# Optimization experiments

Hardware: AMD Instinct MI355X
Metric: run time of the kernel (lower is better)

## Reference

```python
"""Hybrid diffusion / flow-matching backbone trunk over latent tokens with an un-noised context prefix.

Inputs:
  x      (BATCH, SEQ, D_MODEL)      noisy latent tokens, flattened grid (row = t // GRID_W, col = t % GRID_W)
  c      (BATCH, D_MODEL)           per-sample conditioning vector (timestep + pooled condition)
  ctx    (BATCH, CTX_LEN, D_MODEL)  context tokens (no grid, no position)
  c_ctx  (D_MODEL,)                 learned modulation vector used for context tokens instead of c
  plus stacked per-layer weights (leading axis = layer index within its parity class).
Output: (BATCH, SEQ, D_MODEL) latent stream after DEPTH layers and a final RMSNorm.

Layer 2j   : half SwiGLU -> [bidirectional chunkwise mLSTM heads | chunked spatial-gating MLP groups] -> half SwiGLU
Layer 2j+1 : half SwiGLU -> windowed grouped-query attention with sink logits and 2-D axial rotary -> half SwiGLU
Context tokens share all weights, are modulated by c_ctx and only read context tokens; latent tokens read
context + latent (mLSTM scans start from the final context state of the same direction; attention latent
queries see their window plus all context keys in one softmax).
"""
import jax, jax.numpy as jnp
from jax import lax

D_MODEL = 1024
BATCH = 8
SEQ = 2048
DEPTH = 2

CTX_LEN = 256
GRID_W = 64
N_MOD = 9
D_FF = 2816
EPS = 1e-6
A_HEADS = 4
A_HEAD_DIM = 128
A_WIDTH = A_HEADS * A_HEAD_DIM
MLSTM_CHUNK = 128
CONV_W = 3
B_GROUPS = 4
B_GROUP_DIM = 128
B_WIDTH = B_GROUPS * B_GROUP_DIM
SGU_CHUNK = 128
EVEN_IN = 4 * A_WIDTH + 4 * A_HEADS + 2 * B_WIDTH
EVEN_MIX = A_WIDTH + B_WIDTH
C_HEADS = 16
C_KV_HEADS = 4
C_GROUP = C_HEADS // C_KV_HEADS
C_HEAD_DIM = 64
WINDOW = 128
ATTN_BLOCK = 128
ODD_QKV = (C_HEADS + 2 * C_KV_HEADS) * C_HEAD_DIM
ROPE_BASE = 10000.0
N_EVEN = (DEPTH + 1) // 2
N_ODD = DEPTH // 2


f32 = jnp.float32


def _rms_norm(t):
    tf = t.astype(f32)
    return (tf * lax.rsqrt(jnp.mean(tf * tf, axis=-1, keepdims=True) + EPS)).astype(t.dtype)


def _modulation(s, w, b):
    m = s @ w + b
    return m.reshape(s.shape[0], N_MOD, 1, D_MODEL)


def _modulate(h, shift, scale):
    return _rms_norm(h) * (1.0 + scale) + shift


def _swiglu(h, w_in, w_out):
    g, u = jnp.split(h @ w_in, 2, axis=-1)
    return (jax.nn.silu(g) * u) @ w_out


def _axial_rope_tables(T):
    rows = T // GRID_W
    row, col = jnp.meshgrid(jnp.arange(rows), jnp.arange(GRID_W), indexing='ij')
    n_freq = C_HEAD_DIM // 4
    inv = ROPE_BASE ** (-jnp.arange(n_freq, dtype=f32) / n_freq)
    ang = jnp.concatenate([row.reshape(-1, 1).astype(f32) * inv,
                           col.reshape(-1, 1).astype(f32) * inv], axis=-1)
    return jnp.cos(ang), jnp.sin(ang)


def _apply_rope(t, cos, sin):
    x1, x2 = t[..., 0::2], t[..., 1::2]
    cs = cos[None, :, None, :].astype(t.dtype)
    sn = sin[None, :, None, :].astype(t.dtype)
    return jnp.stack([x1 * cs - x2 * sn, x1 * sn + x2 * cs], axis=-1).reshape(t.shape)


def _centred_depthwise_conv(x, w):
    C = x.shape[-1]
    return lax.conv_general_dilated(x, w[:, None, :].astype(x.dtype), window_strides=(1,),
                                    padding=[(CONV_W // 2, CONV_W // 2)],
                                    dimension_numbers=('NWC', 'WIO', 'NWC'),
                                    feature_group_count=C)


def _zero_state(B_):
    return (jnp.zeros((B_, A_HEADS, A_HEAD_DIM, A_HEAD_DIM), f32),
            jnp.zeros((B_, A_HEADS, A_HEAD_DIM), f32),
            jnp.zeros((B_, A_HEADS), f32))


def _mlstm_chunkwise(q, k, v, ig, lf, state):
    '''Stabilised mLSTM in chunkwise-parallel form.
    q, k, v (B, H, T, d) float32 (k pre-scaled by d^-0.5); ig = input-gate pre-activation (B, H, T);
    lf = log forget gate (B, H, T); state = (C (B,H,d,d), n (B,H,d), m (B,H)) with true state = exp(m) * (C, n).
    h_t = (C_t q_t) / max(|n_t . q_t|, 1), evaluated with the running-max stabiliser.'''
    B_, H, T, d = q.shape
    L = MLSTM_CHUNK
    N = T // L
    q = q.reshape(B_, H, N, L, d)
    k = k.reshape(B_, H, N, L, d)
    v = v.reshape(B_, H, N, L, d)
    ig = ig.reshape(B_, H, N, L)
    b = jnp.cumsum(lf.reshape(B_, H, N, L), axis=-1)
    g = b[..., -1]
    a = g[..., None] - b + ig
    m_loc = jnp.max(a, axis=-1)
    w = jnp.exp(a - m_loc[..., None])
    C_loc = jnp.einsum('bhnl,bhnld,bhnle->bhnde', w, k, v)
    n_loc = jnp.einsum('bhnl,bhnld->bhnd', w, k)

    def step(carry, xs):
        C, n, m = carry
        g_j, m_loc_j, C_loc_j, n_loc_j = xs
        m_new = jnp.maximum(g_j + m, m_loc_j)
        dec = jnp.exp(g_j + m - m_new)
        add = jnp.exp(m_loc_j - m_new)
        C_new = dec[..., None, None] * C + add[..., None, None] * C_loc_j
        n_new = dec[..., None] * n + add[..., None] * n_loc_j
        return (C_new, n_new, m_new), (C, n, m)

    xs = (jnp.moveaxis(g, 2, 0), jnp.moveaxis(m_loc, 2, 0),
          jnp.moveaxis(C_loc, 2, 0), jnp.moveaxis(n_loc, 2, 0))
    final, (C_prev, n_prev, m_prev) = lax.scan(step, state, xs)
    C_prev = jnp.moveaxis(C_prev, 0, 2)
    n_prev = jnp.moveaxis(n_prev, 0, 2)
    m_prev = jnp.moveaxis(m_prev, 0, 2)

    e = b + m_prev[..., None]
    tril = jnp.tril(jnp.ones((L, L), dtype=bool))
    Dm = jnp.where(tril, b[..., :, None] - b[..., None, :] + ig[..., None, :], -jnp.inf)
    m_t = jnp.maximum(e, jnp.max(Dm, axis=-1))
    S = jnp.einsum('bhntd,bhnsd->bhnts', q, k) * jnp.exp(Dm - m_t[..., None])
    inter = jnp.exp(e - m_t)
    num = (jnp.einsum('bhnts,bhnse->bhnte', S, v)
           + inter[..., None] * jnp.einsum('bhntd,bhnde->bhnte', q, C_prev))
    den = jnp.sum(S, axis=-1) + inter * jnp.einsum('bhntd,bhnd->bhnt', q, n_prev)
    h = num / jnp.maximum(jnp.abs(den), jnp.exp(-m_t))[..., None]
    return h.reshape(B_, H, T, d), final


def _flip(ts):
    return tuple(jnp.flip(t, axis=2) for t in ts)


def _even_stream_inputs(n, w_in, conv_w, gate_b):
    B_, T, _ = n.shape
    p = n @ w_in
    qk, v, o, gates, uv = jnp.split(
        p, [2 * A_WIDTH, 3 * A_WIDTH, 4 * A_WIDTH, 4 * A_WIDTH + 4 * A_HEADS], axis=-1)
    q, k = jnp.split(jax.nn.silu(_centred_depthwise_conv(qk, conv_w)), 2, axis=-1)

    def heads(t):
        return t.reshape(B_, T, A_HEADS, A_HEAD_DIM).transpose(0, 2, 1, 3).astype(f32)

    q, k, v = heads(q), heads(k) * (A_HEAD_DIM ** -0.5), heads(v)
    gt = (gates.astype(f32) + gate_b.reshape(-1).astype(f32)).reshape(B_, T, 4, A_HEADS).transpose(2, 0, 3, 1)
    fwd = (gt[0], jax.nn.log_sigmoid(gt[1]))
    bwd = (gt[2], jax.nn.log_sigmoid(gt[3]))
    return (q, k, v), fwd, bwd, o, uv


def _spatial_gating(uv, norm_g, ws, sb):
    u, v = jnp.split(jax.nn.gelu(uv), 2, axis=-1)
    v = _rms_norm(v) * norm_g
    B_, T, _ = v.shape
    vb = v.reshape(B_, T // SGU_CHUNK, SGU_CHUNK, B_GROUPS, B_GROUP_DIM)
    mixed = jnp.einsum('gpq,bnqgc->bnpgc', ws, vb) + sb.T[:, :, None]
    return u * mixed.reshape(B_, T, B_WIDTH)


def _even_output(hsum, o, uv, mnorm, sgu_g, ws, sb, w_out):
    B_, H, T, d = hsum.shape
    hn = hsum * lax.rsqrt(jnp.mean(hsum * hsum, axis=-1, keepdims=True) + EPS) * mnorm[None, :, None, :].astype(f32)
    h_a = jax.nn.sigmoid(o) * hn.transpose(0, 2, 1, 3).reshape(B_, T, A_WIDTH).astype(o.dtype)
    h_b = _spatial_gating(uv, sgu_g, ws, sb)
    return jnp.concatenate([h_a, h_b], axis=-1) @ w_out


def _even_mixer(nx, nc, w_in, w_out, conv_w, gate_b, mnorm, sgu_g, ws, sb, need_ctx):
    qkv_c, fw_c, bw_c, o_c, uv_c = _even_stream_inputs(nc, w_in, conv_w, gate_b)
    qkv_x, fw_x, bw_x, o_x, uv_x = _even_stream_inputs(nx, w_in, conv_w, gate_b)
    zero = _zero_state(nx.shape[0])
    hc_f, st_f = _mlstm_chunkwise(*qkv_c, *fw_c, zero)
    hc_b, st_b = _mlstm_chunkwise(*_flip(qkv_c), *_flip(bw_c), zero)
    hx_f, _ = _mlstm_chunkwise(*qkv_x, *fw_x, st_f)
    hx_b, _ = _mlstm_chunkwise(*_flip(qkv_x), *_flip(bw_x), st_b)
    yx = _even_output(hx_f + jnp.flip(hx_b, axis=2), o_x, uv_x, mnorm, sgu_g, ws, sb, w_out)
    yc = None
    if need_ctx:
        yc = _even_output(hc_f + jnp.flip(hc_b, axis=2), o_c, uv_c, mnorm, sgu_g, ws, sb, w_out)
    return yx, yc


def _softmax_with_sink(sink, *scores):
    ref = scores[0]
    s0 = jnp.broadcast_to(sink[None, :, :, None, None].astype(f32), ref.shape[:-1] + (1,))
    p = jax.nn.softmax(jnp.concatenate([s0] + [s.astype(f32) for s in scores], axis=-1), axis=-1)
    parts = []
    off = 1
    for s in scores:
        parts.append(p[..., off:off + s.shape[-1]])
        off += s.shape[-1]
    return parts


def _window_attention(q, k, v, kc, vc, sink):
    B_, T, _, _ = q.shape
    nb = T // ATTN_BLOCK
    scale = C_HEAD_DIM ** -0.5
    qb = (q * scale).reshape(B_, nb, ATTN_BLOCK, C_KV_HEADS, C_GROUP, C_HEAD_DIM).transpose(1, 0, 2, 3, 4, 5)
    pad = ((0, 0), (ATTN_BLOCK, ATTN_BLOCK), (0, 0), (0, 0))
    kp, vp = jnp.pad(k, pad), jnp.pad(v, pad)
    offs = jnp.arange(ATTN_BLOCK)
    band_offs = jnp.arange(3 * ATTN_BLOCK) - ATTN_BLOCK

    def block(args):
        qj, j = args
        start = j * ATTN_BLOCK
        kj = lax.dynamic_slice_in_dim(kp, start, 3 * ATTN_BLOCK, axis=1)
        vj = lax.dynamic_slice_in_dim(vp, start, 3 * ATTN_BLOCK, axis=1)
        qpos = start + offs
        kpos = start + band_offs
        valid = (jnp.abs(qpos[:, None] - kpos[None, :]) <= WINDOW) & (kpos[None, :] >= 0) & (kpos[None, :] < T)
        s_band = jnp.where(valid, jnp.einsum('bqhgd,bkhd->bhgqk', qj, kj).astype(f32), -jnp.inf)
        s_ctx = jnp.einsum('bqhgd,bkhd->bhgqk', qj, kc)
        p_ctx, p_band = _softmax_with_sink(sink, s_ctx, s_band)
        return (jnp.einsum('bhgqk,bkhd->bqhgd', p_ctx.astype(vc.dtype), vc)
                + jnp.einsum('bhgqk,bkhd->bqhgd', p_band.astype(vj.dtype), vj))

    out = lax.map(block, (qb, jnp.arange(nb)))
    return out.transpose(1, 0, 2, 3, 4, 5).reshape(B_, T, C_HEADS * C_HEAD_DIM)


def _context_attention(qc, kc, vc, sink):
    B_, Tc = qc.shape[:2]
    q = (qc * (C_HEAD_DIM ** -0.5)).reshape(B_, Tc, C_KV_HEADS, C_GROUP, C_HEAD_DIM)
    (p,) = _softmax_with_sink(sink, jnp.einsum('bqhgd,bkhd->bhgqk', q, kc))
    return jnp.einsum('bhgqk,bkhd->bqhgd', p.astype(vc.dtype), vc).reshape(B_, Tc, C_HEADS * C_HEAD_DIM)


def _odd_mixer(nx, nc, w_qkv, w_out, sink, cos, sin, need_ctx):
    B_, T, _ = nx.shape
    Tc = nc.shape[1]
    qdim = C_HEADS * C_HEAD_DIM
    kvdim = C_KV_HEADS * C_HEAD_DIM
    q, k, v = jnp.split(nx @ w_qkv, [qdim, qdim + kvdim], axis=-1)
    q = _apply_rope(q.reshape(B_, T, C_HEADS, C_HEAD_DIM), cos, sin)
    k = _apply_rope(k.reshape(B_, T, C_KV_HEADS, C_HEAD_DIM), cos, sin)
    v = v.reshape(B_, T, C_KV_HEADS, C_HEAD_DIM)
    kc, vc = jnp.split(nc @ w_qkv[:, qdim:], 2, axis=-1)
    kc = kc.reshape(B_, Tc, C_KV_HEADS, C_HEAD_DIM)
    vc = vc.reshape(B_, Tc, C_KV_HEADS, C_HEAD_DIM)
    sink = sink.reshape(C_KV_HEADS, C_GROUP)
    yx = _window_attention(q, k, v, kc, vc, sink) @ w_out
    yc = None
    if need_ctx:
        qc = (nc @ w_qkv[:, :qdim]).reshape(B_, Tc, C_HEADS, C_HEAD_DIM)
        yc = _context_attention(qc, kc, vc, sink) @ w_out
    return yx, yc


def setup_inputs(seed: int = 0) -> dict:
    key = jax.random.key(seed)
    ks = jax.random.split(key, 20)
    D = D_MODEL

    def nrm(k, shape, scale):
        return jax.random.normal(k, shape, jnp.float32) * scale

    is_forget = jnp.array([0.0, 1.0, 0.0, 1.0], jnp.float32)[:, None]
    forget_lin = jnp.linspace(3.0, 6.0, A_HEADS, dtype=jnp.float32)[None, :]
    return {
        'x': nrm(ks[0], (BATCH, SEQ, D), 1.0),
        'c': nrm(ks[1], (BATCH, D), 1.0),
        'ctx': nrm(ks[2], (BATCH, CTX_LEN, D), 1.0),
        'c_ctx': nrm(ks[3], (D,), 1.0),
        'ada_w': nrm(ks[4], (DEPTH, D, N_MOD * D), 0.5 * D ** -0.5),
        'ada_b': nrm(ks[5], (DEPTH, N_MOD * D), 0.02),
        'ffn_w_in': nrm(ks[6], (DEPTH, 2, D, 2 * D_FF), D ** -0.5),
        'ffn_w_out': nrm(ks[7], (DEPTH, 2, D_FF, D), D_FF ** -0.5),
        'even_w_in': nrm(ks[8], (N_EVEN, D, EVEN_IN), D ** -0.5),
        'even_w_out': nrm(ks[9], (N_EVEN, EVEN_MIX, D), EVEN_MIX ** -0.5),
        'mlstm_conv': nrm(ks[10], (N_EVEN, CONV_W, 2 * A_WIDTH), CONV_W ** -0.5),
        'mlstm_gate_b': is_forget * forget_lin + nrm(ks[11], (N_EVEN, 4, A_HEADS), 0.1),
        'mlstm_norm': 1.0 + nrm(ks[12], (N_EVEN, A_HEADS, A_HEAD_DIM), 0.05),
        'sgu_norm': 1.0 + nrm(ks[13], (N_EVEN, B_WIDTH), 0.05),
        'sgu_ws': nrm(ks[14], (N_EVEN, B_GROUPS, SGU_CHUNK, SGU_CHUNK), SGU_CHUNK ** -0.5),
        'sgu_b': 1.0 + nrm(ks[15], (N_EVEN, B_GROUPS, SGU_CHUNK), 0.1),
        'odd_w_qkv': nrm(ks[16], (N_ODD, D, ODD_QKV), D ** -0.5),
        'odd_w_out': nrm(ks[17], (N_ODD, C_HEADS * C_HEAD_DIM, D), (C_HEADS * C_HEAD_DIM) ** -0.5),
        'attn_sink': nrm(ks[18], (N_ODD, C_HEADS), 0.5),
        'final_norm': 1.0 + nrm(ks[19], (D,), 0.05),
    }


def reference(x, c, ctx, c_ctx, ada_w, ada_b, ffn_w_in, ffn_w_out, even_w_in, even_w_out,
              mlstm_conv, mlstm_gate_b, mlstm_norm, sgu_norm, sgu_ws, sgu_b,
              odd_w_qkv, odd_w_out, attn_sink, final_norm):
    cos, sin = _axial_rope_tables(x.shape[1])
    sc = jax.nn.silu(c)
    scc = jax.nn.silu(c_ctx)[None]
    h, hc = x, ctx
    for layer in range(DEPTH):
        last = layer == DEPTH - 1
        mod = _modulation(sc, ada_w[layer], ada_b[layer])
        modc = _modulation(scc, ada_w[layer], ada_b[layer])
        h = h + 0.5 * mod[:, 2] * _swiglu(_modulate(h, mod[:, 0], mod[:, 1]),
                                          ffn_w_in[layer, 0], ffn_w_out[layer, 0])
        hc = hc + 0.5 * modc[:, 2] * _swiglu(_modulate(hc, modc[:, 0], modc[:, 1]),
                                             ffn_w_in[layer, 0], ffn_w_out[layer, 0])
        nx = _modulate(h, mod[:, 3], mod[:, 4])
        nc = _modulate(hc, modc[:, 3], modc[:, 4])
        if layer % 2 == 0:
            e = layer // 2
            yx, yc = _even_mixer(nx, nc, even_w_in[e], even_w_out[e], mlstm_conv[e], mlstm_gate_b[e],
                                 mlstm_norm[e], sgu_norm[e], sgu_ws[e], sgu_b[e], not last)
        else:
            o = layer // 2
            yx, yc = _odd_mixer(nx, nc, odd_w_qkv[o], odd_w_out[o], attn_sink[o], cos, sin, not last)
        h = h + mod[:, 5] * yx
        h = h + 0.5 * mod[:, 8] * _swiglu(_modulate(h, mod[:, 6], mod[:, 7]),
                                          ffn_w_in[layer, 1], ffn_w_out[layer, 1])
        if not last:
            hc = hc + modc[:, 5] * yc
            hc = hc + 0.5 * modc[:, 8] * _swiglu(_modulate(hc, modc[:, 6], modc[:, 7]),
                                                 ffn_w_in[layer, 1], ffn_w_out[layer, 1])
    return _rms_norm(h) * final_norm
```

## Files before the change

kernel.hip:

```cpp
#include <hip/hip_runtime.h>
#include <hip/hip_cooperative_groups.h>
#include <cstdio>
#include <cstdint>
namespace cg = cooperative_groups;
namespace pg8 {
#define PG8_LAS __attribute__((address_space(3)))
typedef unsigned short bf16_t;
typedef short bf16x8 __attribute__((ext_vector_type(8)));
typedef float f32x4 __attribute__((ext_vector_type(4)));
typedef unsigned u32x4 __attribute__((ext_vector_type(4)));
constexpr int BM = 256, BK = 64, HALF = 128, HTB = HALF * BK * 2  , STAGE_BYTES = 8 * HTB, NXCD = 8, WGM = 8;

__host__ __device__ __forceinline__ int lds_byte(int r, int c) { const int st = (r >> 4) * 2 + (c >> 5), rr = r & 15, cc = c & 31, ob = rr * 64 + cc * 2; return st * 1024 + (ob ^ (((ob >> 9) & 1) << 5)); }
__host__ __device__ __forceinline__ void stage_rc(int b, int& R, int& C) { const int st = b / 1024, sb = b % 1024, swz = sb ^ (((sb >> 9) & 1) << 5); R = (st >> 1) * 16 + swz / 64; C = (st & 1) * 32 + (swz % 64) / 2; }
__host__ __device__ __forceinline__ int perm32(int rho) { const int n = rho >> 4, i = rho & 15; return 8 * (i >> 2) + 4 * n + (i & 3); }

struct Unit { int pm, pn; };
struct Gemm { const bf16_t* A; const bf16_t* Bt; int M, N, K; };

struct StaticOrder {
    int nM, nN, nwg, G, c;
    __host__ __device__ void init(int M, int N, int G_, int c_) { nM = M / BM; nN = N / BM; nwg = nM * nN; G = G_; c = c_; }
    __host__ __device__ bool next(int i, Unit& u) const {
        const long L = (long)i * G + c; if (L >= nwg) return false;
        int wgid = (int)L; { const int q = nwg / NXCD, r = nwg % NXCD, xcd = wgid % NXCD, off = wgid / NXCD; wgid = (xcd < r ? xcd * (q + 1) : r * (q + 1) + (xcd - r) * q) + off; }
        const int nig = WGM * nN, gid = wgid / nig, fm = gid * WGM, gsz = (nM - fm) < WGM ? (nM - fm) : WGM;
        u.pm = fm + ((wgid % nig) % gsz); u.pn = (wgid % nig) / gsz; return true;
    }
    __device__ __forceinline__ void a_ready(const Unit&) const {}
    __device__ __forceinline__ void done(const Unit&) const {}
};

__device__ __forceinline__ unsigned cvt_pk_bf16(float lo, float hi) { unsigned r; asm volatile("v_cvt_pk_bf16_f32 %0, %1, %2" : "=v"(r) : "v"(lo), "v"(hi)); return r; }
typedef float f32x2 __attribute__((ext_vector_type(2)));
template <class Epi, class Sched, bool ALIGN_EPI = false, bool SP2 = false>
__device__ __forceinline__ void gemm_phase(PG8_LAS unsigned char* lds, const Gemm g, const Sched& S, const Epi& E) {
    int tid_ = threadIdx.x; asm volatile("" : "+v"(tid_)); const int tid = tid_, wid = __builtin_amdgcn_readfirstlane(tid >> 6), lane = tid & 63, wr = wid >> 2, wc = wid & 3, fr = lane & 15, fq = lane >> 4;
    const int K = g.K, nt = K / BK;
    unsigned voffA[2], voffB[2];
#pragma unroll
    for (int i = 0; i < 2; ++i) { int R, C; stage_rc(tid * 16 + i * 8192, R, C); const int Rb = Epi::PERM ? ((R & ~31) + perm32(R & 31)) : R;
        voffA[i] = (unsigned)(R * K + C) * 2u; voffB[i] = (unsigned)(Rb * K + C) * 2u; }
    const size_t kstep = (size_t)(BK * 2);
    const size_t hstep = (size_t)HALF * K * 2;
    const size_t tstep = 2 * hstep;
    const unsigned ldsw = (unsigned)wid * 1024u;
    const int aoff = lds_byte(wr * 64 + fr, fq * 8), boff = lds_byte(wc * 32 + fr, fq * 8);
#define PG8_SA(b, h) (((b) * 2 + (h)) * HTB)
#define PG8_SB(b, h) ((4 + (b) * 2 + (h)) * HTB)
#define PG8_STAGE(bufoff, gbase, voff) do { _Pragma("unroll") for (int _i = 0; _i < 2; ++_i) \
        __builtin_amdgcn_global_load_lds((const unsigned*)((const char*)(gbase) + (voff)[_i]), (PG8_LAS unsigned*)(lds + (bufoff) + ldsw + _i * 8192), 16, 0, 0); } while (0)
#define PG8_LDA(dst, b, h) do { _Pragma("unroll") for (int m = 0; m < 4; ++m) _Pragma("unroll") for (int k = 0; k < 2; ++k) dst[m][k] = *(const PG8_LAS bf16x8*)(lds + PG8_SA(b, h) + aoff + m * 2048 + k * 1024); } while (0)
#define PG8_LDB(dst, b, h) do { _Pragma("unroll") for (int n = 0; n < 2; ++n) _Pragma("unroll") for (int k = 0; k < 2; ++k) dst[n][k] = *(const PG8_LAS bf16x8*)(lds + PG8_SB(b, h) + boff + n * 2048 + k * 1024); } while (0)
#define PG8_MMA(ai, bj, At, Bt) do { __builtin_amdgcn_s_setprio(1); _Pragma("unroll") for (int m = 0; m < 4; ++m) _Pragma("unroll") for (int n = 0; n < 2; ++n) _Pragma("unroll") for (int k = 0; k < 2; ++k) \
        acc[ai][bj][m][n] = __builtin_amdgcn_mfma_f32_16x16x32_bf16(Bt[n][k], At[m][k], acc[ai][bj][m][n], 0, 0, 0); __builtin_amdgcn_s_setprio(0); } while (0)
#define PG8_WAIT_V(n) asm volatile("s_waitcnt vmcnt(" #n ")" ::: "memory")
#define PG8_WAIT_L(n) asm volatile("s_waitcnt lgkmcnt(" #n ")" ::: "memory")
#define PG8_BAR __builtin_amdgcn_s_barrier()
#define PG8_SCHED __builtin_amdgcn_sched_barrier(0)
    Unit cur, nxt; int ui = 0;
    if (!S.next(0, cur)) return;
    f32x4 acc[2][2][4][2];
#pragma unroll
    for (int a = 0; a < 2; ++a)
#pragma unroll
        for (int b = 0; b < 2; ++b)
#pragma unroll
            for (int m = 0; m < 4; ++m)
#pragma unroll
                for (int n = 0; n < 2; ++n) acc[a][b][m][n] = (f32x4){0.f, 0.f, 0.f, 0.f};
    bf16x8 At[4][2], B0[2][2], B1[2][2];
    const char* cA = (const char*)g.A + (size_t)cur.pm * tstep; const char* cB = (const char*)g.Bt + (size_t)cur.pn * tstep;
    S.a_ready(cur);
    if constexpr (SP2) {
        PG8_STAGE(PG8_SB(0, 0), cB, voffB); PG8_STAGE(PG8_SB(0, 1), cB + hstep, voffB); PG8_STAGE(PG8_SA(0, 0), cA, voffA); PG8_STAGE(PG8_SA(0, 1), cA + hstep, voffA);
        if (wr == 1) PG8_BAR;
        PG8_WAIT_V(2); PG8_BAR;
        PG8_STAGE(PG8_SB(1, 0), cB + kstep, voffB); PG8_STAGE(PG8_SA(1, 0), cA + kstep, voffA); PG8_STAGE(PG8_SB(1, 1), cB + hstep + kstep, voffB);
        PG8_WAIT_V(6); PG8_BAR;
    } else {
        PG8_STAGE(PG8_SB(0, 0), cB, voffB); PG8_STAGE(PG8_SA(0, 0), cA, voffA); PG8_STAGE(PG8_SB(0, 1), cB + hstep, voffB); PG8_STAGE(PG8_SA(0, 1), cA + hstep, voffA);
        if (wr == 1) PG8_BAR;
        PG8_WAIT_V(4); PG8_BAR;
        PG8_STAGE(PG8_SB(1, 0), cB + kstep, voffB); PG8_STAGE(PG8_SA(1, 0), cA + kstep, voffA); PG8_STAGE(PG8_SB(1, 1), cB + hstep + kstep, voffB);
        PG8_WAIT_V(6); PG8_BAR;
    }
    for (;;) {
        const bool has_next = S.next(ui + 1, nxt);
        const char* nA = has_next ? (const char*)g.A + (size_t)nxt.pm * tstep : cA; const char* nB = has_next ? (const char*)g.Bt + (size_t)nxt.pn * tstep : cB;
        for (int t = 0; t < nt; t += 2) {
            const bool last = (t == nt - 2);
            const char* a1 = cA + (size_t)(t + 1) * kstep;
            const char* a2 = last ? nA : cA + (size_t)(t + 2) * kstep; const char* b2 = last ? nB : cB + (size_t)(t + 2) * kstep;
            const char* a3 = a2 + kstep; const char* b3 = b2 + kstep;
            if (last && has_next) S.a_ready(nxt);
            if constexpr (SP2) {
            PG8_LDB(B0, 0, 0); PG8_LDB(B1, 0, 1); PG8_SCHED; PG8_LDA(At, 0, 0); PG8_STAGE(PG8_SA(1, 1), a1 + hstep, voffA);
            PG8_WAIT_V(8); PG8_WAIT_L(0); PG8_BAR; PG8_MMA(0, 0, At, B0); PG8_MMA(0, 1, At, B1); PG8_BAR; PG8_SCHED;
            PG8_LDA(At, 0, 1); PG8_STAGE(PG8_SB(0, 0), b2, voffB); PG8_STAGE(PG8_SB(0, 1), b2 + hstep, voffB); PG8_STAGE(PG8_SA(0, 0), a2, voffA);
            PG8_WAIT_V(8); PG8_WAIT_L(0); PG8_BAR; PG8_MMA(1, 0, At, B0); PG8_MMA(1, 1, At, B1); PG8_BAR; PG8_SCHED;
            PG8_LDB(B0, 1, 0); PG8_LDB(B1, 1, 1); PG8_SCHED; PG8_LDA(At, 1, 0); PG8_STAGE(PG8_SA(0, 1), a2 + hstep, voffA);
            PG8_WAIT_V(8); PG8_WAIT_L(0); PG8_BAR; PG8_MMA(0, 0, At, B0); PG8_MMA(0, 1, At, B1); PG8_BAR; PG8_SCHED;
            PG8_LDA(At, 1, 1); PG8_STAGE(PG8_SB(1, 0), b3, voffB); PG8_STAGE(PG8_SB(1, 1), b3 + hstep, voffB); PG8_STAGE(PG8_SA(1, 0), a3, voffA);
            PG8_WAIT_V(8); PG8_WAIT_L(0); PG8_BAR; PG8_MMA(1, 0, At, B0); PG8_MMA(1, 1, At, B1); PG8_BAR; PG8_SCHED;
            } else {
            PG8_LDB(B0, 0, 0); PG8_SCHED; PG8_LDA(At, 0, 0); PG8_STAGE(PG8_SA(1, 1), a1 + hstep, voffA);
            PG8_WAIT_L(8); PG8_BAR; PG8_WAIT_L(0); PG8_MMA(0, 0, At, B0); PG8_BAR; PG8_SCHED;
            PG8_LDB(B1, 0, 1); PG8_STAGE(PG8_SB(0, 0), b2, voffB);
            PG8_BAR; PG8_WAIT_L(0); PG8_MMA(0, 1, At, B1); PG8_BAR;
            PG8_LDA(At, 0, 1); PG8_STAGE(PG8_SA(0, 0), a2, voffA);
            PG8_BAR; PG8_WAIT_L(0); PG8_MMA(1, 0, At, B0); PG8_BAR; PG8_SCHED;
            PG8_STAGE(PG8_SB(0, 1), b2 + hstep, voffB);
            PG8_WAIT_V(6); PG8_BAR; PG8_MMA(1, 1, At, B1); PG8_BAR;
            PG8_LDB(B0, 1, 0); PG8_SCHED; PG8_LDA(At, 1, 0); PG8_STAGE(PG8_SA(0, 1), a2 + hstep, voffA);
            PG8_WAIT_L(8); PG8_BAR; PG8_WAIT_L(0); PG8_MMA(0, 0, At, B0); PG8_BAR; PG8_SCHED;
            PG8_LDB(B1, 1, 1); PG8_STAGE(PG8_SB(1, 0), b3, voffB);
            PG8_BAR; PG8_WAIT_L(0); PG8_MMA(0, 1, At, B1); PG8_BAR;
            PG8_LDA(At, 1, 1); PG8_STAGE(PG8_SA(1, 0), a3, voffA);
            PG8_BAR; PG8_WAIT_L(0); PG8_MMA(1, 0, At, B0); PG8_BAR; PG8_SCHED;
            PG8_STAGE(PG8_SB(1, 1), b3 + hstep, voffB);
            PG8_WAIT_V(6); PG8_BAR; PG8_MMA(1, 1, At, B1); PG8_BAR;
            }
        }
        if constexpr (ALIGN_EPI) { if (wr == 0) PG8_BAR; }
        if constexpr (!Epi::AFTER_DRAIN) { E(acc, cur, wr, wc, fr, fq); S.done(cur); }
        if (!has_next) break;
#pragma unroll
        for (int a = 0; a < 2; ++a)
#pragma unroll
            for (int b = 0; b < 2; ++b)
#pragma unroll
                for (int m = 0; m < 4; ++m)
#pragma unroll
                    for (int n = 0; n < 2; ++n) acc[a][b][m][n] = (f32x4){0.f, 0.f, 0.f, 0.f};
        cur = nxt; cA = nA; cB = nB; ++ui;
        if constexpr (ALIGN_EPI) { if (wr == 1) PG8_BAR; }
    }
    PG8_WAIT_V(0);
    if constexpr (!ALIGN_EPI) { if (wr == 0) PG8_BAR; }
    PG8_BAR;
    if constexpr (Epi::AFTER_DRAIN) { E.fused(acc, cur, wr, wc, fr, fq, lds, wid, lane); S.done(cur); }
#undef PG8_SA
#undef PG8_SB
#undef PG8_STAGE
#undef PG8_LDA
#undef PG8_LDB
#undef PG8_MMA
#undef PG8_WAIT_V
#undef PG8_WAIT_L
#undef PG8_BAR
#undef PG8_SCHED
}
}
#define LAS __attribute__((address_space(3)))
typedef unsigned short bf16_t;
typedef short bf16x8 __attribute__((ext_vector_type(8)));
typedef float f32x4 __attribute__((ext_vector_type(4)));
typedef float f32x2 __attribute__((ext_vector_type(2)));
typedef unsigned u32x4 __attribute__((ext_vector_type(4)));
typedef unsigned u32x2 __attribute__((ext_vector_type(2)));

constexpr int D = 1024, NB = 8, SEQ = 2048, CTXL = 256, DFF = 2816;
constexpr int MX = NB * SEQ;
constexpr int MC = NB * CTXL;
constexpr int MT = MX + MC;
constexpr int NMOD = 9;
constexpr int NEV = 3072;
constexpr int NQKV = 1536;
constexpr float EPS = 1e-6f;
constexpr int LDS_BYTES = 147456;
constexpr int NTHREADS = 512;

constexpr size_t MiB = 1u << 20;
constexpr size_t SZ_WIN = (size_t)5632 * 1024 * 2, SZ_WOUT = (size_t)1024 * 2816 * 2;
constexpr size_t WS_WIN = 0;
constexpr size_t WS_WOUT = WS_WIN + 4 * SZ_WIN;
constexpr size_t WS_WEIN = WS_WOUT + 4 * SZ_WOUT;
constexpr size_t WS_WEOUT = WS_WEIN + (size_t)3072 * 1024 * 2;
constexpr size_t WS_WQKV = WS_WEOUT + (size_t)1024 * 1024 * 2;
constexpr size_t WS_WOOUT = WS_WQKV + (size_t)1536 * 1024 * 2;
constexpr size_t WS_MOD = WS_WOOUT + (size_t)1024 * 1024 * 2;
constexpr size_t WS_WG = WS_MOD + (size_t)2 * 9 * 9216 * 4;
constexpr size_t WS_ROPE = WS_WG + (size_t)16 * 1024 * 4;
constexpr size_t WS_GATES = WS_ROPE + 8192;
constexpr size_t WS_HC = WS_GATES + (size_t)MT * 16 * 4;
constexpr size_t WS_A0 = ((WS_HC + (size_t)MC * D * 4 + 255) / 256) * 256;
constexpr size_t WS_A1 = WS_A0 + (size_t)2 * MT * 512 * 4;
constexpr size_t WS_BIG = WS_A1 + (size_t)MT * D * 2;
constexpr size_t WS_CTL = WS_BIG + (size_t)MT * 3072 * 2;
constexpr size_t CTL_BYTES = 16384;
constexpr size_t WS_END = WS_CTL + CTL_BYTES;

struct Args {
    const float* x; const float* c; const float* ctx; const float* c_ctx; const float* ada_w; const float* ada_b;
    const float* ffn_w_in; const float* ffn_w_out; const float* even_w_in; const float* even_w_out;
    const float* mlstm_conv; const float* mlstm_gate_b; const float* mlstm_norm; const float* sgu_norm; const float* sgu_ws; const float* sgu_b;
    const float* odd_w_qkv; const float* odd_w_out; const float* attn_sink; const float* final_norm;
    float* out; unsigned char* ws; int ph_lo, ph_hi;
};

typedef const __attribute__((address_space(4))) Args* kargp;
__device__ __forceinline__ kargp kargs() { kargp p = (kargp)__builtin_amdgcn_kernarg_segment_ptr(); asm volatile("" : "+s"(p)); return p; }
#define KA(f) (kargs()->f)
typedef __bf16 bf16x2_t __attribute__((ext_vector_type(2)));
__device__ __forceinline__ unsigned pk2(float lo, float hi) { f32x2 v = {lo, hi}; bf16x2_t b = __builtin_convertvector(v, bf16x2_t); return __builtin_bit_cast(unsigned, b); }
__device__ __forceinline__ bf16_t f2bf(float f) { return (bf16_t)(pk2(f, 0.f) & 0xffffu); }
__device__ __forceinline__ float bf2f(bf16_t v) { return __uint_as_float(((unsigned)v) << 16); }
__device__ __forceinline__ float bflo(unsigned w) { return __uint_as_float(w << 16); }
__device__ __forceinline__ float bfhi(unsigned w) { return __uint_as_float(w & 0xffff0000u); }
__device__ __forceinline__ float silu_f(float v) { return v * __builtin_amdgcn_rcpf(1.f + __expf(-v)); }
__device__ __forceinline__ float sigmoid_f(float v) { return __builtin_amdgcn_rcpf(1.f + __expf(-v)); }
__device__ __forceinline__ float gelu_tanh(float v) {
    const float z = 0.7978845608028654f * (v + 0.044715f * v * v * v);
    const float t = 1.f - 2.f * __builtin_amdgcn_rcpf(1.f + __expf(2.f * z));
    return 0.5f * v * (1.f + t);
}
__device__ __forceinline__ float wave_sum(float v) {
#pragma unroll
    for (int o = 1; o < 64; o <<= 1) v += __shfl_xor(v, o);
    return v;
}
__device__ __forceinline__ float wave_max(float v) {
#pragma unroll
    for (int o = 1; o < 64; o <<= 1) v = fmaxf(v, __shfl_xor(v, o));
    return v;
}
__device__ __forceinline__ f32x4 mfma16(bf16x8 a, bf16x8 b, f32x4 c) { return __builtin_amdgcn_mfma_f32_16x16x32_bf16(a, b, c, 0, 0, 0); }
__device__ __forceinline__ bf16x8 ldsfrag(const LAS unsigned char* p) { return *(const LAS bf16x8*)p; }

namespace pg8 {
struct EpiSwiglu {
    static constexpr bool PERM = true, AFTER_DRAIN = false;
    bf16_t* O;
    __device__ __forceinline__ void operator()(const f32x4 (&acc)[2][2][4][2], const Unit& u, int wr, int wc, int fr, int fq) const {
        const int row0 = u.pm * BM + wr * 64 + fr, col0 = u.pn * 128 + wc * 32 + 8 * fq;
#pragma unroll
        for (int ai = 0; ai < 2; ++ai)
#pragma unroll
            for (int m = 0; m < 4; ++m) {
                bf16_t* rowp = O + (size_t)(row0 + ai * HALF + m * 16) * DFF + col0;
                const f32x4 g0 = acc[ai][0][m][0], g1 = acc[ai][0][m][1], u0 = acc[ai][1][m][0], u1 = acc[ai][1][m][1];
                u32x4 w;
                w.x = ::pk2(::silu_f(g0[0]) * u0[0], ::silu_f(g0[1]) * u0[1]); w.y = ::pk2(::silu_f(g0[2]) * u0[2], ::silu_f(g0[3]) * u0[3]);
                w.z = ::pk2(::silu_f(g1[0]) * u1[0], ::silu_f(g1[1]) * u1[1]); w.w = ::pk2(::silu_f(g1[2]) * u1[2], ::silu_f(g1[3]) * u1[3]);
                *(u32x4*)rowp = w;
            }
    }
};
struct EpiResid {
    static constexpr bool PERM = false, AFTER_DRAIN = false;
    const float* bx; const float* bc; float* ox; float* oc; const float* gate;
    float coef;
    __device__ __forceinline__ void operator()(const f32x4 (&acc)[2][2][4][2], const Unit& u, int wr, int wc, int fr, int fq) const {
        const bool isx = u.pm < 64;
        const int bi = isx ? (u.pm >> 3) : 8;
        const float* base = isx ? bx : bc - (size_t)MX * D;
        float* outp = isx ? ox : oc - (size_t)MX * D;
        const int row0 = u.pm * BM + wr * 64 + fr, col0 = u.pn * BM + wc * 32 + 4 * fq;
        const float* gp = gate + (size_t)bi * 9216 + col0;
#pragma unroll
        for (int bj = 0; bj < 2; ++bj)
#pragma unroll
            for (int n = 0; n < 2; ++n) {
                const f32x4 gv = *(const f32x4*)(gp + bj * HALF + n * 16) * coef;
#pragma unroll
                for (int ai = 0; ai < 2; ++ai)
#pragma unroll
                    for (int m = 0; m < 4; ++m) {
                        const size_t off = (size_t)(row0 + ai * HALF + m * 16) * D + col0 + bj * HALF + n * 16;
                        const f32x4 b = *(const f32x4*)(base + off);
                        *(f32x4*)(outp + off) = b + gv * acc[ai][bj][m][n];
                        if (m & 1) asm volatile("" ::: "memory");
                    }
            }
    }
};
struct EpiPlain {
    static constexpr bool PERM = true, AFTER_DRAIN = false;
    bf16_t* O; int ldc;
    __device__ __forceinline__ void operator()(const f32x4 (&acc)[2][2][4][2], const Unit& u, int wr, int wc, int fr, int fq) const {
        const int row0 = u.pm * BM + wr * 64 + fr, col0 = u.pn * BM + wc * 32 + 8 * fq;
#pragma unroll
        for (int ai = 0; ai < 2; ++ai)
#pragma unroll
            for (int m = 0; m < 4; ++m) {
                bf16_t* rowp = O + (size_t)(row0 + ai * HALF + m * 16) * ldc + col0;
#pragma unroll
                for (int bj = 0; bj < 2; ++bj) {
                    const f32x4 v0 = acc[ai][bj][m][0], v1 = acc[ai][bj][m][1];
                    u32x4 w; w.x = ::pk2(v0[0], v0[1]); w.y = ::pk2(v0[2], v0[3]); w.z = ::pk2(v1[0], v1[1]); w.w = ::pk2(v1[2], v1[3]);
                    *(u32x4*)(rowp + bj * HALF) = w;
                }
            }
    }
};
struct EpiQKV {
    static constexpr bool PERM = true, AFTER_DRAIN = false;
    bf16_t* O; const float* rope;
    __device__ __forceinline__ void operator()(const f32x4 (&acc)[2][2][4][2], const Unit& u, int wr, int wc, int fr, int fq) const {
        const int row0 = u.pm * BM + wr * 64 + fr;
        const bool isx = u.pm < 64;
#pragma unroll
        for (int bj = 0; bj < 2; ++bj) {
            const int col0 = u.pn * BM + bj * HALF + wc * 32 + 8 * fq;
            const bool dorope = isx && (col0 < 1280);
            const float qs = (col0 < 1024) ? 0.125f : 1.f;
            const int p0 = (col0 & 63) >> 1;
            const int f0 = p0 & 15;
#pragma unroll
            for (int ai = 0; ai < 2; ++ai)
#pragma unroll
                for (int m = 0; m < 4; ++m) {
                    const int row = row0 + ai * HALF + m * 16;
                    f32x4 v0 = acc[ai][bj][m][0] * qs, v1 = acc[ai][bj][m][1] * qs;
                    if (dorope) {
                        const int t = row & 2047;
                        const int pos = (p0 < 16) ? (t >> 6) : (t & 63);
                        const f32x4 cs0 = *(const f32x4*)(rope + (pos * 16 + f0) * 2), cs1 = *(const f32x4*)(rope + (pos * 16 + f0) * 2 + 4);
                        f32x4 r0, r1;
                        r0[0] = v0[0] * cs0[0] - v0[1] * cs0[1]; r0[1] = v0[0] * cs0[1] + v0[1] * cs0[0];
                        r0[2] = v0[2] * cs0[2] - v0[3] * cs0[3]; r0[3] = v0[2] * cs0[3] + v0[3] * cs0[2];
                        r1[0] = v1[0] * cs1[0] - v1[1] * cs1[1]; r1[1] = v1[0] * cs1[1] + v1[1] * cs1[0];
                        r1[2] = v1[2] * cs1[2] - v1[3] * cs1[3]; r1[3] = v1[2] * cs1[3] + v1[3] * cs1[2];
                        v0 = r0; v1 = r1;
                    }
                    u32x4 w; w.x = ::pk2(v0[0], v0[1]); w.y = ::pk2(v0[2], v0[3]); w.z = ::pk2(v1[0], v1[1]); w.w = ::pk2(v1[2], v1[3]);
                    *(u32x4*)(O + (size_t)row * NQKV + col0) = w;
                }
        }
    }
};
}

__device__ __forceinline__ void tr_item(const float* W, int ldw, int k0, int srccol0, bf16_t* WT, int K, int destrow0, LAS float* scr, int lane) {
#pragma unroll 8
    for (int i = 0; i < 32; ++i) { const int kk = 2 * i + (lane >> 5); scr[kk * 33 + (lane & 31)] = W[(size_t)(k0 + kk) * ldw + srccol0 + (lane & 31)]; }
    asm volatile("s_waitcnt lgkmcnt(0)" ::: "memory");
    const int c = lane & 7;
#pragma unroll
    for (int j = 0; j < 4; ++j) { const int n = (lane >> 3) + 8 * j; const LAS float* s = scr + (8 * c) * 33 + n;
        u32x4 o; o.x = pk2(s[0 * 33], s[1 * 33]); o.y = pk2(s[2 * 33], s[3 * 33]); o.z = pk2(s[4 * 33], s[5 * 33]); o.w = pk2(s[6 * 33], s[7 * 33]);
        *(u32x4*)(WT + (size_t)(destrow0 + n) * K + k0 + 8 * c) = o; }
    asm volatile("s_waitcnt lgkmcnt(0)" ::: "memory");
}

__device__ __forceinline__ void p0_phase(LAS unsigned char* lds) {
    int tid_ = threadIdx.x; asm volatile("" : "+v"(tid_)); const int tid = tid_, lane = tid & 63, wid = __builtin_amdgcn_readfirstlane(tid >> 6), G = gridDim.x;
    unsigned char* ws = KA(ws);
    {
        LAS float* s = (LAS float*)lds;
        LAS float* red = (LAS float*)(lds + 36864);
        for (int i = tid; i < 9 * 1024; i += NTHREADS) { const float v = (i < 8192) ? KA(c)[i] : KA(c_ctx)[i - 8192]; s[i] = v / (1.f + expf(-v)); }
        __syncthreads();
        float* mod = (float*)(ws + WS_MOD);
        for (int tile = blockIdx.x; tile < 288; tile += G) {
            const int l = tile / 144, cg = tile % 144, n = cg * 64 + lane, kg = wid;
            float acc[9];
#pragma unroll
            for (int bi = 0; bi < 9; ++bi) acc[bi] = 0.f;
            const float* wp = KA(ada_w) + ((size_t)l * 1024 + kg * 128) * 9216 + n;
#pragma unroll 4
            for (int kk = 0; kk < 128; ++kk) {
                const float w = wp[(size_t)kk * 9216];
#pragma unroll
                for (int bi = 0; bi < 9; ++bi) acc[bi] += s[bi * 1024 + kg * 128 + kk] * w;
            }
#pragma unroll
            for (int bi = 0; bi < 9; ++bi) red[(kg * 9 + bi) * 64 + lane] = acc[bi];
            __syncthreads();
            for (int i = tid; i < 576; i += NTHREADS) {
                const int bi = i >> 6, cc = i & 63; float sum = 0.f;
#pragma unroll
                for (int k2 = 0; k2 < 8; ++k2) sum += red[(k2 * 9 + bi) * 64 + cc];
                mod[((size_t)l * 9 + bi) * 9216 + cg * 64 + cc] = sum + KA(ada_b)[l * 9216 + cg * 64 + cc];
            }
            __syncthreads();
        }
    }
    {
        const int gt = blockIdx.x * NTHREADS + tid, GT = G * NTHREADS;
        float* wg = (float*)(ws + WS_WG);
        for (int i = gt; i < 16 * 1024; i += GT) { const int g = i >> 10, k = i & 1023; wg[i] = KA(even_w_in)[(size_t)k * 3088 + 2048 + g]; }
        float* rope = (float*)(ws + WS_ROPE);
        for (int i = gt; i < 64 * 16; i += GT) { const int pos = i >> 4, f = i & 15; const float inv = powf(10000.f, -(float)f / 16.f); const float ang = (float)pos * inv; rope[2 * i] = cosf(ang); rope[2 * i + 1] = sinf(ang); }
    }
    {
        LAS float* scr = (LAS float*)(lds + wid * 16384);
        const int gw = blockIdx.x * 8 + wid, NGW = G * 8;
        constexpr int I_IN = 16 * 176, I_OUT = 44 * 32, I_EIN = 16 * 96, I_SQ = 16 * 32, I_QKV = 16 * 48;
        constexpr int NITEMS = 4 * I_IN + 4 * I_OUT + I_EIN + I_SQ + I_QKV + I_SQ;
        for (int it = gw; it < NITEMS; it += NGW) {
            int r = it;
            if (r < 4 * I_IN) { const int mi = r / I_IN; r -= mi * I_IN; const int kb = r / 176, nb = r % 176; const int n0 = nb * 32;
                const int dest = (n0 < 2816) ? ((n0 >> 7) * 256 + (n0 & 127)) : ((((n0 - 2816) >> 7) * 256) + 128 + ((n0 - 2816) & 127));
                tr_item(KA(ffn_w_in) + (size_t)mi * 1024 * 5632, 5632, kb * 64, n0, (bf16_t*)(ws + WS_WIN + mi * SZ_WIN), 1024, dest, scr, lane); continue; }
            r -= 4 * I_IN;
            if (r < 4 * I_OUT) { const int mi = r / I_OUT; r -= mi * I_OUT; const int kb = r / 32, nb = r % 32;
                tr_item(KA(ffn_w_out) + (size_t)mi * 2816 * 1024, 1024, kb * 64, nb * 32, (bf16_t*)(ws + WS_WOUT + mi * SZ_WOUT), 2816, nb * 32, scr, lane); continue; }
            r -= 4 * I_OUT;
            if (r < I_EIN) { const int kb = r / 96, nb = r % 96; const int src = nb < 64 ? nb * 32 : 2064 + (nb - 64) * 32;
                tr_item(KA(even_w_in), 3088, kb * 64, src, (bf16_t*)(ws + WS_WEIN), 1024, nb * 32, scr, lane); continue; }
            r -= I_EIN;
            if (r < I_SQ) { const int kb = r / 32, nb = r % 32; tr_item(KA(even_w_out), 1024, kb * 64, nb * 32, (bf16_t*)(ws + WS_WEOUT), 1024, nb * 32, scr, lane); continue; }
            r -= I_SQ;
            if (r < I_QKV) { const int kb = r / 48, nb = r % 48; tr_item(KA(odd_w_qkv), 1536, kb * 64, nb * 32, (bf16_t*)(ws + WS_WQKV), 1024, nb * 32, scr, lane); continue; }
            r -= I_QKV;
            { const int kb = r / 32, nb = r % 32; tr_item(KA(odd_w_out), 1024, kb * 64, nb * 32, (bf16_t*)(ws + WS_WOOUT), 1024, nb * 32, scr, lane); }
        }
    }
}

template <bool GATES>
__device__ __forceinline__ void norm_phase(LAS unsigned char* lds, const float* hx, const float* hc, bf16_t* A0, const float* modl, int shift_i, int scale_i, int nrows,
                                           const float* wg, const float* gate_b, float* gates) {
    int tid_ = threadIdx.x; asm volatile("" : "+v"(tid_)); const int tid = tid_, lane = tid & 63, wid = __builtin_amdgcn_readfirstlane(tid >> 6), G = gridDim.x;
    LAS float* wgs = (LAS float*)lds;
    if (GATES) { for (int i = tid; i < 16 * 1024 / 4; i += NTHREADS) ((LAS f32x4*)wgs)[i] = ((const f32x4*)wg)[i]; __syncthreads(); }
    for (int R = blockIdx.x * 8 + wid; R < nrows; R += G * 8) {
        const bool isx = R < MX;
        const float* src = isx ? hx + (size_t)R * D : hc + (size_t)(R - MX) * D;
        const int bi = isx ? (R >> 11) : 8;
        const float* mb = modl + (size_t)bi * 9216;
        f32x4 v[4]; float ss = 0.f;
#pragma unroll
        for (int j = 0; j < 4; ++j) { v[j] = *(const f32x4*)(src + 256 * j + 4 * lane); ss += (v[j][0] * v[j][0] + v[j][1] * v[j][1]) + (v[j][2] * v[j][2] + v[j][3] * v[j][3]); }
        const float rstd = 1.0f / sqrtf(wave_sum(ss) * (1.f / D) + EPS);
#pragma unroll
        for (int j = 0; j < 4; ++j) {
            const f32x4 sc = *(const f32x4*)(mb + scale_i * 1024 + 256 * j + 4 * lane), sh = *(const f32x4*)(mb + shift_i * 1024 + 256 * j + 4 * lane);
            v[j] = v[j] * rstd * (sc + 1.f) + sh;
            u32x2 w; w.x = pk2(v[j][0], v[j][1]); w.y = pk2(v[j][2], v[j][3]);
            *(u32x2*)(A0 + (size_t)R * D + 256 * j + 4 * lane) = w;
        }
        if (GATES) {
            float mine = 0.f;
#pragma unroll 1
            for (int g = 0; g < 16; ++g) {
                float d = 0.f;
#pragma unroll
                for (int j = 0; j < 4; ++j) { const f32x4 w = *(const LAS f32x4*)(wgs + g * 1024 + 256 * j + 4 * lane); d += (v[j][0] * w[0] + v[j][1] * w[1]) + (v[j][2] * w[2] + v[j][3] * w[3]); }
                d = wave_sum(d);
                if (lane == g) mine = d;
            }
            if (lane < 16) gates[(size_t)R * 16 + lane] = mine + gate_b[lane];
        }
    }
    if (GATES) __syncthreads();
}

__device__ __forceinline__ void mlstm_phase(LAS unsigned char* lds, const bf16_t* P, const float* gates, const float* convw, float* Hdir) {
    int tid_ = threadIdx.x; asm volatile("" : "+v"(tid_)); const int tid = tid_, lane = tid & 63, wid = __builtin_amdgcn_readfirstlane(tid >> 6), r = lane & 15, q = lane >> 4;
    constexpr int LD = 136, LDB = LD * 2;
    constexpr int OFF_Q = 0, OFF_K = 34816, OFF_KT = 69632, OFF_VT = 104448, OFF_VW = 113152, OFF_CT = 121856, OFF_SC = 130560;
    LAS bf16_t* Qs = (LAS bf16_t*)(lds + OFF_Q); LAS bf16_t* Ks = (LAS bf16_t*)(lds + OFF_K); LAS bf16_t* Kt = (LAS bf16_t*)(lds + OFF_KT);
    LAS bf16_t* Vt = (LAS bf16_t*)(lds + OFF_VT); LAS bf16_t* Vw = (LAS bf16_t*)(lds + OFF_VW); LAS bf16_t* Ct = (LAS bf16_t*)(lds + OFF_CT);
    LAS float* sc = (LAS float*)(lds + OFF_SC);
    LAS float* rowf = sc; LAS float* dmb = sc + 128; LAS float* inter = sc + 256; LAS float* wl = sc + 384; LAS float* en = sc + 512; LAS float* qn = sc + 640; LAS float* nvec = sc + 768; LAS float* misc = sc + 896; LAS float* cw = sc + 1024;
    const int seg = tid & 15;
    for (int unit = blockIdx.x; unit < 256; unit += gridDim.x) {
        const int es = unit & 3, dir = (unit >> 2) & 1, h = (unit >> 3) & 3, b = unit >> 5;
        for (int i = tid; i < 768; i += NTHREADS) { const int qk = i / 384, j = (i % 384) >> 7, ch = i & 127; cw[i] = convw[j * 1024 + qk * 512 + h * 128 + ch]; }
        for (int i = tid; i < 32 * LD / 2; i += NTHREADS) ((LAS unsigned*)Ct)[i] = 0u;
        if (tid < 128) nvec[tid] = 0.f;
        f32x4 Cacc[2]; Cacc[0] = (f32x4){0.f, 0.f, 0.f, 0.f}; Cacc[1] = Cacc[0];
        float m_state = 0.f;
        __syncthreads();
        for (int ci = 0; ci < 18; ++ci) {
            int cc, sbase, T;
            if (ci < 2) { cc = dir ? 1 - ci : ci; sbase = MX + b * CTXL; T = CTXL; } else { cc = dir ? 17 - ci : ci - 2; sbase = b * SEQ; T = SEQ; }
            if (wid == 0) {
                float ig[2], bc[2];
#pragma unroll
                for (int hf = 0; hf < 2; ++hf) { const int l = lane + 64 * hf; const int R = sbase + cc * 128 + (dir ? 127 - l : l);
                    ig[hf] = gates[(size_t)R * 16 + dir * 8 + h]; const float fg = gates[(size_t)R * 16 + dir * 8 + 4 + h];
                    bc[hf] = fminf(fg, 0.f) - log1pf(expf(-fabsf(fg))); }
#pragma unroll
                for (int off = 1; off < 64; off <<= 1) { const float t0 = __shfl_up(bc[0], off), t1 = __shfl_up(bc[1], off); if (lane >= off) { bc[0] += t0; bc[1] += t1; } }
                bc[1] += __shfl(bc[0], 63);
                const float g = __shfl(bc[1], 63);
                const float d0 = ig[0] - bc[0], d1 = ig[1] - bc[1];
                float p0 = d0, p1 = d1;
#pragma unroll
                for (int off = 1; off < 64; off <<= 1) { const float t0 = __shfl_up(p0, off), t1 = __shfl_up(p1, off); if (lane >= off) { p0 = fmaxf(p0, t0); p1 = fmaxf(p1, t1); } }
                p1 = fmaxf(p1, __shfl(p0, 63));
                const float a0 = g + d0, a1 = g + d1;
                const float mloc = wave_max(fmaxf(a0, a1));
                const float m_new = fmaxf(g + m_state, mloc);
                const float dec = expf(g + m_state - m_new);
                const float mt0 = bc[0] + fmaxf(m_state, p0), mt1 = bc[1] + fmaxf(m_state, p1);
                rowf[lane] = bc[0] - mt0; rowf[lane + 64] = bc[1] - mt1;
                dmb[lane] = d0; dmb[lane + 64] = d1;
                inter[lane] = expf(bc[0] + m_state - mt0); inter[lane + 64] = expf(bc[1] + m_state - mt1);
                wl[lane] = expf(a0 - m_new); wl[lane + 64] = expf(a1 - m_new);
                en[lane] = expf(-mt0); en[lane + 64] = expf(-mt1);
                if (lane == 0) misc[0] = dec;
                m_state = m_new;
            }
#pragma unroll 1
            for (int it = 0; it < 4; ++it) {
                const int l = (tid + NTHREADS * it) >> 4;
                const int tin = cc * 128 + (dir ? 127 - l : l);
                const bf16_t* pr = P + (size_t)(sbase + tin) * NEV + h * 128 + seg * 8;
                const u32x4 z = (u32x4){0u, 0u, 0u, 0u};
                {
                    const u32x4 c0 = *(const u32x4*)pr; const u32x4 pv = tin > 0 ? *(const u32x4*)(pr - NEV) : z; const u32x4 nx = tin < T - 1 ? *(const u32x4*)(pr + NEV) : z;
                    float y[8];
#pragma unroll
                    for (int hf = 0; hf < 2; ++hf) {
                        const f32x4 w0 = *(const LAS f32x4*)(cw + 0 * 128 + seg * 8 + 4 * hf), w1 = *(const LAS f32x4*)(cw + 1 * 128 + seg * 8 + 4 * hf), w2v = *(const LAS f32x4*)(cw + 2 * 128 + seg * 8 + 4 * hf);
                        y[4 * hf + 0] = w0[0] * bflo(pv[2 * hf]) + w1[0] * bflo(c0[2 * hf]) + w2v[0] * bflo(nx[2 * hf]);
                        y[4 * hf + 1] = w0[1] * bfhi(pv[2 * hf]) + w1[1] * bfhi(c0[2 * hf]) + w2v[1] * bfhi(nx[2 * hf]);
                        y[4 * hf + 2] = w0[2] * bflo(pv[2 * hf + 1]) + w1[2] * bflo(c0[2 * hf + 1]) + w2v[2] * bflo(nx[2 * hf + 1]);
                        y[4 * hf + 3] = w0[3] * bfhi(pv[2 * hf + 1]) + w1[3] * bfhi(c0[2 * hf + 1]) + w2v[3] * bfhi(nx[2 * hf + 1]);
                    }
                    u32x4 o;
#pragma unroll
                    for (int w2 = 0; w2 < 4; ++w2) o[w2] = pk2(silu_f(y[2 * w2]), silu_f(y[2 * w2 + 1]));
                    *(LAS u32x4*)(Qs + l * LD + seg * 8) = o;
                }
                {
                    const bf16_t* pk = pr + 512;
                    const u32x4 c0 = *(const u32x4*)pk; const u32x4 pv = tin > 0 ? *(const u32x4*)(pk - NEV) : z; const u32x4 nx = tin < T - 1 ? *(const u32x4*)(pk + NEV) : z;
                    float y[8];
#pragma unroll
                    for (int hf = 0; hf < 2; ++hf) {
                        const f32x4 w0 = *(const LAS f32x4*)(cw + 3 * 128 + seg * 8 + 4 * hf), w1 = *(const LAS f32x4*)(cw + 4 * 128 + seg * 8 + 4 * hf), w2v = *(const LAS f32x4*)(cw + 5 * 128 + seg * 8 + 4 * hf);
                        y[4 * hf + 0] = w0[0] * bflo(pv[2 * hf]) + w1[0] * bflo(c0[2 * hf]) + w2v[0] * bflo(nx[2 * hf]);
                        y[4 * hf + 1] = w0[1] * bfhi(pv[2 * hf]) + w1[1] * bfhi(c0[2 * hf]) + w2v[1] * bfhi(nx[2 * hf]);
                        y[4 * hf + 2] = w0[2] * bflo(pv[2 * hf + 1]) + w1[2] * bflo(c0[2 * hf + 1]) + w2v[2] * bflo(nx[2 * hf + 1]);
                        y[4 * hf + 3] = w0[3] * bfhi(pv[2 * hf + 1]) + w1[3] * bfhi(c0[2 * hf + 1]) + w2v[3] * bfhi(nx[2 * hf + 1]);
                    }
                    u32x4 o;
#pragma unroll
                    for (int w2 = 0; w2 < 4; ++w2) { o[w2] = pk2(silu_f(y[2 * w2]) * 0.08838834764831845f, silu_f(y[2 * w2 + 1]) * 0.08838834764831845f);
                        Kt[(seg * 8 + 2 * w2) * LD + l] = (bf16_t)(o[w2] & 0xffffu); Kt[(seg * 8 + 2 * w2 + 1) * LD + l] = (bf16_t)(o[w2] >> 16); }
                    *(LAS u32x4*)(Ks + l * LD + seg * 8) = o;
                }
            }
            __syncthreads();
            const float dec = misc[0];
            {
                const int l = tid >> 2, sg = tid & 3;
                const int tin = cc * 128 + (dir ? 127 - l : l);
                const u32x4 vv = *(const u32x4*)(P + (size_t)(sbase + tin) * NEV + 1024 + h * 128 + es * 32 + sg * 8);
                const float w = wl[l];
#pragma unroll
                for (int w2 = 0; w2 < 4; ++w2) {
                    Vt[(sg * 8 + 2 * w2) * LD + l] = (bf16_t)(vv[w2] & 0xffffu); Vt[(sg * 8 + 2 * w2 + 1) * LD + l] = (bf16_t)(vv[w2] >> 16);
                    Vw[(sg * 8 + 2 * w2) * LD + l] = f2bf(bflo(vv[w2]) * w); Vw[(sg * 8 + 2 * w2 + 1) * LD + l] = f2bf(bfhi(vv[w2]) * w);
                }
            }
            f32x4 sacc[8];
            {
                bf16x8 af[4];
#pragma unroll
                for (int ks = 0; ks < 4; ++ks) af[ks] = ldsfrag(lds + OFF_Q + (16 * wid + r) * LDB + (32 * ks + 8 * q) * 2);
#pragma unroll
                for (int jb = 0; jb < 8; ++jb) {
                    sacc[jb] = (f32x4){0.f, 0.f, 0.f, 0.f};
                    if (jb <= wid) {
#pragma unroll
                        for (int ks = 0; ks < 4; ++ks) sacc[jb] = mfma16(af[ks], ldsfrag(lds + OFF_K + (16 * jb + r) * LDB + (32 * ks + 8 * q) * 2), sacc[jb]);
                    }
                }
            }
            {
                const int t = tid >> 2, part = tid & 3; float s = 0.f;
#pragma unroll
                for (int i = 0; i < 4; ++i) {
                    const u32x4 qv = *(const LAS u32x4*)(Qs + t * LD + part * 32 + i * 8);
                    const f32x4 n0 = *(const LAS f32x4*)(nvec + part * 32 + i * 8), n1 = *(const LAS f32x4*)(nvec + part * 32 + i * 8 + 4);
                    s += bflo(qv[0]) * n0[0] + bfhi(qv[0]) * n0[1] + bflo(qv[1]) * n0[2] + bfhi(qv[1]) * n0[3] + bflo(qv[2]) * n1[0] + bfhi(qv[2]) * n1[1] + bflo(qv[3]) * n1[2] + bfhi(qv[3]) * n1[3];
                }
                s += __shfl_xor(s, 1); s += __shfl_xor(s, 2);
                if (part == 0) qn[t] = s;
            }
            __syncthreads();
            LAS bf16_t* Ss = Ks;
            float rs[4] = {0.f, 0.f, 0.f, 0.f};
            {
                const f32x4 rf = *(const LAS f32x4*)(rowf + 16 * wid + 4 * q);
#pragma unroll
                for (int jb = 0; jb < 8; ++jb) {
                    if (jb <= wid) {
                        const int s = 16 * jb + r; const float dm = dmb[s];
#pragma unroll
                        for (int reg = 0; reg < 4; ++reg) { const int t = 16 * wid + 4 * q + reg;
                            const float v = (s <= t) ? sacc[jb][reg] * __expf(rf[reg] + dm) : 0.f;
                            rs[reg] += v; Ss[t * LD + s] = f2bf(v); }
                    } else if (jb == wid + 1 && !(wid & 1)) {
#pragma unroll
                        for (int reg = 0; reg < 4; ++reg) Ss[(16 * wid + 4 * q + reg) * LD + 16 * jb + r] = 0;
                    }
                }
#pragma unroll
                for (int reg = 0; reg < 4; ++reg) { rs[reg] += __shfl_xor(rs[reg], 1); rs[reg] += __shfl_xor(rs[reg], 2); rs[reg] += __shfl_xor(rs[reg], 4); rs[reg] += __shfl_xor(rs[reg], 8); }
            }
            {
                const int nks = (wid >> 1) + 1;
                const f32x4 it4 = *(const LAS f32x4*)(inter + 16 * wid + 4 * q), qn4 = *(const LAS f32x4*)(qn + 16 * wid + 4 * q), en4 = *(const LAS f32x4*)(en + 16 * wid + 4 * q);
                bf16x8 qf[4];
#pragma unroll
                for (int ks = 0; ks < 4; ++ks) qf[ks] = ldsfrag(lds + OFF_Q + (16 * wid + r) * LDB + (32 * ks + 8 * q) * 2);
#pragma unroll
                for (int nt = 0; nt < 2; ++nt) {
                    f32x4 a1 = (f32x4){0.f, 0.f, 0.f, 0.f}, a2 = a1;
#pragma unroll
                    for (int ks = 0; ks < 4; ++ks) {
                        if (ks < nks) a1 = mfma16(ldsfrag(lds + OFF_K + (16 * wid + r) * LDB + (32 * ks + 8 * q) * 2), ldsfrag(lds + OFF_VT + (16 * nt + r) * LDB + (32 * ks + 8 * q) * 2), a1);
                        a2 = mfma16(qf[ks], ldsfrag(lds + OFF_CT + (16 * nt + r) * LDB + (32 * ks + 8 * q) * 2), a2);
                    }
#pragma unroll
                    for (int reg = 0; reg < 4; ++reg) {
                        const int t = 16 * wid + 4 * q + reg;
                        const float den = rs[reg] + it4[reg] * qn4[reg];
                        const float hv = (a1[reg] + it4[reg] * a2[reg]) / fmaxf(fabsf(den), en4[reg]);
                        const int R = sbase + cc * 128 + (dir ? 127 - t : t);
                        Hdir[((size_t)dir * MT + R) * 512 + h * 128 + es * 32 + 16 * nt + r] = hv;
                    }
                }
            }
            {
                bf16x8 kf[4];
#pragma unroll
                for (int ks = 0; ks < 4; ++ks) kf[ks] = ldsfrag(lds + OFF_KT + (16 * wid + r) * LDB + (32 * ks + 8 * q) * 2);
#pragma unroll
                for (int nt = 0; nt < 2; ++nt) {
                    Cacc[nt] = Cacc[nt] * dec;
#pragma unroll
                    for (int ks = 0; ks < 4; ++ks) Cacc[nt] = mfma16(kf[ks], ldsfrag(lds + OFF_VW + (16 * nt + r) * LDB + (32 * ks + 8 * q) * 2), Cacc[nt]);
                }
            }
            float nnew;
            {
                const int d = tid >> 2, part = tid & 3; float s = 0.f;
#pragma unroll
                for (int i = 0; i < 4; ++i) {
                    const u32x4 kv = *(const LAS u32x4*)(Kt + d * LD + part * 32 + i * 8);
                    const f32x4 w0 = *(const LAS f32x4*)(wl + part * 32 + i * 8), w1 = *(const LAS f32x4*)(wl + part * 32 + i * 8 + 4);
                    s += bflo(kv[0]) * w0[0] + bfhi(kv[0]) * w0[1] + bflo(kv[1]) * w0[2] + bfhi(kv[1]) * w0[3] + bflo(kv[2]) * w1[0] + bfhi(kv[2]) * w1[1] + bflo(kv[3]) * w1[2] + bfhi(kv[3]) * w1[3];
                }
                s += __shfl_xor(s, 1); s += __shfl_xor(s, 2);
                nnew = dec * nvec[d] + s;
            }
            __syncthreads();
#pragma unroll
            for (int nt = 0; nt < 2; ++nt) { u32x2 w; w.x = pk2(Cacc[nt][0], Cacc[nt][1]); w.y = pk2(Cacc[nt][2], Cacc[nt][3]); *(LAS u32x2*)(Ct + (16 * nt + r) * LD + 16 * wid + 4 * q) = w; }
            if ((tid & 3) == 0) nvec[tid >> 2] = nnew;
        }
        __syncthreads();
    }
}

__device__ __forceinline__ void sgu_phase(LAS unsigned char* lds, const bf16_t* P, const float* sgu_norm, const float* sgu_ws, const float* sgu_b, bf16_t* A1) {
    int tid_ = threadIdx.x; asm volatile("" : "+v"(tid_)); const int tid = tid_, lane = tid & 63, wid = __builtin_amdgcn_readfirstlane(tid >> 6), r = lane & 15, q = lane >> 4;
    constexpr int LD = 136, LDB = LD * 2, OFF_W = 0, OFF_V = 34816, OFF_R = 69632;
    LAS bf16_t* Ws = (LAS bf16_t*)(lds + OFF_W); LAS bf16_t* Vt = (LAS bf16_t*)(lds + OFF_V); LAS float* rstd = (LAS float*)(lds + OFF_R);
    for (int unit = blockIdx.x; unit < 576; unit += gridDim.x) {
        const int g = unit & 3, n = (unit >> 2) % 18, b = unit / 72;
        const int rbase = n < 2 ? MX + b * CTXL + n * 128 : b * SEQ + (n - 2) * 128;
        {
            const int tok = tid >> 2, part = tid & 3; float ss = 0.f;
            const bf16_t* pv = P + (size_t)(rbase + tok) * NEV + 2560 + part * 128;
#pragma unroll 4
            for (int i = 0; i < 16; ++i) { const u32x4 w = *(const u32x4*)(pv + i * 8);
#pragma unroll
                for (int k = 0; k < 4; ++k) { const float a0 = gelu_tanh(bflo(w[k])), a1 = gelu_tanh(bfhi(w[k])); ss += a0 * a0 + a1 * a1; } }
            ss += __shfl_xor(ss, 1); ss += __shfl_xor(ss, 2);
            if (part == 0) rstd[tok] = 1.0f / sqrtf(ss * (1.f / 512.f) + EPS);
        }
#pragma unroll
        for (int it = 0; it < 4; ++it) { const int i = tid + NTHREADS * it; const int p = i >> 4, sg = i & 15;
            const float* wp = sgu_ws + ((size_t)g * 128 + p) * 128 + sg * 8; const f32x4 w0 = *(const f32x4*)wp, w1 = *(const f32x4*)(wp + 4);
            u32x4 o; o.x = pk2(w0[0], w0[1]); o.y = pk2(w0[2], w0[3]); o.z = pk2(w1[0], w1[1]); o.w = pk2(w1[2], w1[3]);
            *(LAS u32x4*)(Ws + p * LD + sg * 8) = o; }
        __syncthreads();
#pragma unroll
        for (int it = 0; it < 4; ++it) { const int i = tid + NTHREADS * it; const int tq = i >> 4, sg = i & 15;
            const u32x4 w = *(const u32x4*)(P + (size_t)(rbase + tq) * NEV + 2560 + g * 128 + sg * 8);
            const float rq = rstd[tq];
            const f32x4 g0 = *(const f32x4*)(sgu_norm + g * 128 + sg * 8), g1 = *(const f32x4*)(sgu_norm + g * 128 + sg * 8 + 4);
            Vt[(sg * 8 + 0) * LD + tq] = f2bf(gelu_tanh(bflo(w[0])) * rq * g0[0]); Vt[(sg * 8 + 1) * LD + tq] = f2bf(gelu_tanh(bfhi(w[0])) * rq * g0[1]);
            Vt[(sg * 8 + 2) * LD + tq] = f2bf(gelu_tanh(bflo(w[1])) * rq * g0[2]); Vt[(sg * 8 + 3) * LD + tq] = f2bf(gelu_tanh(bfhi(w[1])) * rq * g0[3]);
            Vt[(sg * 8 + 4) * LD + tq] = f2bf(gelu_tanh(bflo(w[2])) * rq * g1[0]); Vt[(sg * 8 + 5) * LD + tq] = f2bf(gelu_tanh(bfhi(w[2])) * rq * g1[1]);
            Vt[(sg * 8 + 6) * LD + tq] = f2bf(gelu_tanh(bflo(w[3])) * rq * g1[2]); Vt[(sg * 8 + 7) * LD + tq] = f2bf(gelu_tanh(bfhi(w[3])) * rq * g1[3]); }
        __syncthreads();
        {
            bf16x8 af[4];
#pragma unroll
            for (int ks = 0; ks < 4; ++ks) af[ks] = ldsfrag(lds + OFF_W + (16 * wid + r) * LDB + (32 * ks + 8 * q) * 2);
            const f32x4 sb4 = *(const f32x4*)(sgu_b + g * 128 + 16 * wid + 4 * q);
#pragma unroll
            for (int jb = 0; jb < 8; ++jb) {
                f32x4 acc = (f32x4){0.f, 0.f, 0.f, 0.f};
#pragma unroll
                for (int ks = 0; ks < 4; ++ks) acc = mfma16(af[ks], ldsfrag(lds + OFF_V + (16 * jb + r) * LDB + (32 * ks + 8 * q) * 2), acc);
#pragma unroll
                for (int reg = 0; reg < 4; ++reg) { const int p = 16 * wid + 4 * q + reg; const size_t R = (size_t)(rbase + p);
                    const float uu = gelu_tanh(bf2f(P[R * NEV + 2048 + g * 128 + 16 * jb + r]));
                    A1[R * D + 512 + g * 128 + 16 * jb + r] = f2bf(uu * (acc[reg] + sb4[reg])); }
            }
        }
        __syncthreads();
    }
}

__device__ __forceinline__ void combine_phase(const float* Hdir, const bf16_t* P, const float* mnorm, bf16_t* A1) {
    int tid_ = threadIdx.x; asm volatile("" : "+v"(tid_)); const int tid = tid_, lane = tid & 63, wid = __builtin_amdgcn_readfirstlane(tid >> 6);
    for (int R = blockIdx.x * 8 + wid; R < MT; R += gridDim.x * 8) {
        const int col = lane * 8;
        const float* p0 = Hdir + (size_t)R * 512 + col; const float* p1 = Hdir + ((size_t)MT + R) * 512 + col;
        const f32x4 a0 = *(const f32x4*)p0 + *(const f32x4*)p1, a1 = *(const f32x4*)(p0 + 4) + *(const f32x4*)(p1 + 4);
        float ss = (a0[0] * a0[0] + a0[1] * a0[1]) + (a0[2] * a0[2] + a0[3] * a0[3]) + (a1[0] * a1[0] + a1[1] * a1[1]) + (a1[2] * a1[2] + a1[3] * a1[3]);
        ss += __shfl_xor(ss, 1); ss += __shfl_xor(ss, 2); ss += __shfl_xor(ss, 4); ss += __shfl_xor(ss, 8);
        const float rstd = 1.0f / sqrtf(ss * (1.f / 128.f) + EPS);
        const f32x4 m0 = *(const f32x4*)(mnorm + col), m1 = *(const f32x4*)(mnorm + col + 4);
        const u32x4 ov = *(const u32x4*)(P + (size_t)R * NEV + 1536 + col);
        u32x4 w;
        w.x = pk2(sigmoid_f(bflo(ov[0])) * a0[0] * rstd * m0[0], sigmoid_f(bfhi(ov[0])) * a0[1] * rstd * m0[1]);
        w.y = pk2(sigmoid_f(bflo(ov[1])) * a0[2] * rstd * m0[2], sigmoid_f(bfhi(ov[1])) * a0[3] * rstd * m0[3]);
        w.z = pk2(sigmoid_f(bflo(ov[2])) * a1[0] * rstd * m1[0], sigmoid_f(bfhi(ov[2])) * a1[1] * rstd * m1[1]);
        w.w = pk2(sigmoid_f(bflo(ov[3])) * a1[2] * rstd * m1[2], sigmoid_f(bfhi(ov[3])) * a1[3] * rstd * m1[3]);
        *(u32x4*)(A1 + (size_t)R * D + col) = w;
    }
}

__device__ __forceinline__ void attn_phase(LAS unsigned char* lds, const bf16_t* QKV, const float* sink, bf16_t* A1) {
    int tid_ = threadIdx.x; asm volatile("" : "+v"(tid_)); const int tid = tid_, lane = tid & 63, wid = __builtin_amdgcn_readfirstlane(tid >> 6), r = lane & 15, q = lane >> 4;
    constexpr int LK = 72, LKB = LK * 2, OFF_K = 0, OFF_V = 9216, OFF_P = 18432, PSZ = 64 * LKB;
    LAS bf16_t* Ks = (LAS bf16_t*)(lds + OFF_K); LAS bf16_t* Vt = (LAS bf16_t*)(lds + OFF_V);
    LAS bf16_t* Ps = (LAS bf16_t*)(lds + OFF_P + wid * PSZ);
    const LAS unsigned char* Pb = lds + OFF_P + wid * PSZ;
    for (int unit = blockIdx.x; unit < 512; unit += gridDim.x) {
        const int hk = unit & 3, j = (unit >> 2) & 15, b = unit >> 6;
        const int g = wid >> 1, hq = hk * 4 + g, tok0 = (wid & 1) * 64;
        const int qrow0 = b * SEQ + j * 128 + tok0;
        bf16x8 qf[4][2];
#pragma unroll
        for (int mt = 0; mt < 4; ++mt)
#pragma unroll
            for (int ks = 0; ks < 2; ++ks) qf[mt][ks] = *(const bf16x8*)(QKV + (size_t)(qrow0 + 16 * mt + r) * NQKV + hq * 64 + 32 * ks + 8 * q);
        float mrun[4][4], lrun[4][4]; f32x4 oacc[4][4];
        const float sk = sink[hq];
#pragma unroll
        for (int mt = 0; mt < 4; ++mt)
#pragma unroll
            for (int i = 0; i < 4; ++i) { mrun[mt][i] = sk; lrun[mt][i] = 1.f; oacc[mt][i] = (f32x4){0.f, 0.f, 0.f, 0.f}; }
        for (int ti = 0; ti < 10; ++ti) {
            int krow0, kpos0; bool band;
            if (ti < 4) { krow0 = MX + b * CTXL + ti * 64; kpos0 = 0; band = false; }
            else { const int kb = j - 1 + ((ti - 4) >> 1); if (kb < 0 || kb > 15) continue; kpos0 = kb * 128 + ((ti - 4) & 1) * 64; krow0 = b * SEQ + kpos0; band = (kb != j); }
            __syncthreads();
            {
                const int key = tid >> 3, sg = tid & 7;
                const bf16_t* kp = QKV + (size_t)(krow0 + key) * NQKV + 1024 + hk * 64 + sg * 8;
                const u32x4 kv = *(const u32x4*)kp; const u32x4 vv = *(const u32x4*)(kp + 256);
                *(LAS u32x4*)(Ks + key * LK + sg * 8) = kv;
#pragma unroll
                for (int w2 = 0; w2 < 4; ++w2) { Vt[(sg * 8 + 2 * w2) * LK + key] = (bf16_t)(vv[w2] & 0xffffu); Vt[(sg * 8 + 2 * w2 + 1) * LK + key] = (bf16_t)(vv[w2] >> 16); }
            }
            __syncthreads();
#pragma unroll
            for (int mt = 0; mt < 4; ++mt) {
                f32x4 s[4];
#pragma unroll
                for (int nt = 0; nt < 4; ++nt) {
                    const bf16x8 k0 = ldsfrag(lds + OFF_K + (16 * nt + r) * LKB + (8 * q) * 2), k1 = ldsfrag(lds + OFF_K + (16 * nt + r) * LKB + (32 + 8 * q) * 2);
                    f32x4 a = (f32x4){0.f, 0.f, 0.f, 0.f}; a = mfma16(qf[mt][0], k0, a); a = mfma16(qf[mt][1], k1, a); s[nt] = a;
                }
                if (band) {
#pragma unroll
                    for (int nt = 0; nt < 4; ++nt)
#pragma unroll
                        for (int i = 0; i < 4; ++i) { const int qp = j * 128 + tok0 + 16 * mt + 4 * q + i, kp = kpos0 + 16 * nt + r; const int df = qp - kp;
                            if (df > 128 || df < -128) s[nt][i] = -1e30f; }
                }
#pragma unroll
                for (int i = 0; i < 4; ++i) {
                    float mx = fmaxf(fmaxf(s[0][i], s[1][i]), fmaxf(s[2][i], s[3][i]));
                    mx = fmaxf(mx, __shfl_xor(mx, 1)); mx = fmaxf(mx, __shfl_xor(mx, 2)); mx = fmaxf(mx, __shfl_xor(mx, 4)); mx = fmaxf(mx, __shfl_xor(mx, 8));
                    const float mn = fmaxf(mrun[mt][i], mx), alpha = __expf(mrun[mt][i] - mn);
                    float rsum = 0.f;
#pragma unroll
                    for (int nt = 0; nt < 4; ++nt) { const float p = __expf(s[nt][i] - mn); rsum += p; Ps[(16 * mt + 4 * q + i) * LK + 16 * nt + r] = f2bf(p); }
                    rsum += __shfl_xor(rsum, 1); rsum += __shfl_xor(rsum, 2); rsum += __shfl_xor(rsum, 4); rsum += __shfl_xor(rsum, 8);
                    lrun[mt][i] = lrun[mt][i] * alpha + rsum; mrun[mt][i] = mn;
#pragma unroll
                    for (int nt = 0; nt < 4; ++nt) oacc[mt][nt][i] *= alpha;
                }
                asm volatile("" ::: "memory");
            }
#pragma unroll
            for (int nt = 0; nt < 4; ++nt) {
                const bf16x8 v0 = ldsfrag(lds + OFF_V + (16 * nt + r) * LKB + (8 * q) * 2), v1 = ldsfrag(lds + OFF_V + (16 * nt + r) * LKB + (32 + 8 * q) * 2);
#pragma unroll
                for (int mt = 0; mt < 4; ++mt) {
                    oacc[mt][nt] = mfma16(ldsfrag(Pb + (16 * mt + r) * LKB + (8 * q) * 2), v0, oacc[mt][nt]);
                    oacc[mt][nt] = mfma16(ldsfrag(Pb + (16 * mt + r) * LKB + (32 + 8 * q) * 2), v1, oacc[mt][nt]);
                }
            }
        }
#pragma unroll
        for (int mt = 0; mt < 4; ++mt)
#pragma unroll
            for (int i = 0; i < 4; ++i) { const float inv = 1.f / lrun[mt][i]; const size_t R = (size_t)(qrow0 + 16 * mt + 4 * q + i);
#pragma unroll
                for (int nt = 0; nt < 4; ++nt) A1[R * D + hq * 64 + 16 * nt + r] = f2bf(oacc[mt][nt][i] * inv); }
    }
    __syncthreads();
}

__device__ __forceinline__ void final_phase(float* out, const float* fnorm) {
    int tid_ = threadIdx.x; asm volatile("" : "+v"(tid_)); const int tid = tid_, lane = tid & 63, wid = __builtin_amdgcn_readfirstlane(tid >> 6);
    for (int R = blockIdx.x * 8 + wid; R < MX; R += gridDim.x * 8) {
        float* src = out + (size_t)R * D;
        f32x4 v[4]; float ss = 0.f;
#pragma unroll
        for (int j = 0; j < 4; ++j) { v[j] = *(const f32x4*)(src + 256 * j + 4 * lane); ss += (v[j][0] * v[j][0] + v[j][1] * v[j][1]) + (v[j][2] * v[j][2] + v[j][3] * v[j][3]); }
        const float rstd = 1.0f / sqrtf(wave_sum(ss) * (1.f / D) + EPS);
#pragma unroll
        for (int j = 0; j < 4; ++j) { const f32x4 w = *(const f32x4*)(fnorm + 256 * j + 4 * lane); *(f32x4*)(src + 256 * j + 4 * lane) = v[j] * rstd * w; }
    }
}

#define GAS __attribute__((address_space(1)))
typedef GAS unsigned gu32;
#define RLX_AGENT __ATOMIC_RELAXED, __HIP_MEMORY_SCOPE_AGENT
#define XB_TMO      128
#define XB_XCNT(j)  (256  + 64 * (j))
#define XB_XSUB(j)  (1280 + 64 * (j))
#define XB_XGEN(j)  (2304 + 64 * (j))
#define XB_TOP      3328
#define XB_TOPGEN   3392
#define XCD_BAR_WORDS 3456
#define XB_SPIN_CAP (1u << 18)

__device__ __forceinline__ unsigned xb_ld(unsigned* p)              { return __hip_atomic_load(p, __ATOMIC_RELAXED, __HIP_MEMORY_SCOPE_AGENT); }
__device__ __forceinline__ unsigned xb_add(unsigned* p, unsigned v) { return __hip_atomic_fetch_add(p, v, __ATOMIC_RELAXED, __HIP_MEMORY_SCOPE_AGENT); }
__device__ __forceinline__ unsigned xb_xcc_id() { return (unsigned)__builtin_amdgcn_s_getreg((3 << 11) | 20) & 0xFu; }
#define XB_SPIN(cond, bar) do { unsigned _sp = 0; while (cond) { __builtin_amdgcn_s_sleep(1); \
    if ((++_sp & 255u) == 0u) { if (xb_ld(&(bar)[XB_TMO])) break; if (_sp > XB_SPIN_CAP) { atomicAdd(&(bar)[XB_TMO], 1u); break; } } } } while (0)

struct XcdBarrier {
    unsigned* bar; unsigned x;
    volatile LAS unsigned* st;
};

__device__ __forceinline__ XcdBarrier xcd_barrier_post(unsigned* bar, volatile LAS unsigned* st) {
    XcdBarrier b; b.bar = bar; b.x = xb_xcc_id(); b.st = st;
    if (threadIdx.x == 0) (void)xb_add(&bar[XB_XCNT(b.x)], 1u);
    return b;
}
__device__ __forceinline__ void xcd_barrier_complete(unsigned* bar, unsigned x, unsigned& nloc, unsigned& nx) {
    const unsigned G = gridDim.x * gridDim.y * gridDim.z;
    unsigned sum, cnt, mine, sp = 0u;
    for (;;) {
        sum = 0u; cnt = 0u; mine = 0u;
#pragma unroll
        for (unsigned j = 0; j < 16; ++j) { const unsigned c = xb_ld(&bar[XB_XCNT(j)]); sum += c; cnt += (c > 0u) ? 1u : 0u; mine = (j == x) ? c : mine; }
        if (sum == G) break;
        __builtin_amdgcn_s_sleep(1);
        if ((++sp & 255u) == 0u) { if (xb_ld(&bar[XB_TMO])) break; if (sp > XB_SPIN_CAP) { atomicAdd(&bar[XB_TMO], 1u); break; } }
    }
    nloc = mine > 0u ? mine : 1u; nx = cnt > 0u ? cnt : 1u;
}

__device__ __forceinline__ void xcd_barrier(const XcdBarrier& b) {
    asm volatile("s_waitcnt vmcnt(0)" ::: "memory");
    __syncthreads();
    if (threadIdx.x == 0) {
        unsigned* bar = b.bar;
        __builtin_amdgcn_s_waitcnt(0);
        unsigned nloc = b.st[0], nx = b.st[1];
        if (nloc == 0u) { xcd_barrier_complete(bar, b.x, nloc, nx); b.st[0] = nloc; b.st[1] = nx; }
        const unsigned old = xb_add(&bar[XB_XSUB(b.x)], 1u);
        const unsigned gen = old / nloc;
        if (old + 1u == (gen + 1u) * nloc) {
            __builtin_amdgcn_fence(__ATOMIC_RELEASE, "agent");
            asm volatile("s_waitcnt vmcnt(0)" ::: "memory");
            const unsigned og = xb_add(&bar[XB_TOP], 1u);
            const unsigned tg = og / nx;
            if (og + 1u == (tg + 1u) * nx) xb_add(&bar[XB_TOPGEN], 1u);
            else XB_SPIN(xb_ld(&bar[XB_TOPGEN]) == tg, bar);
            __builtin_amdgcn_fence(__ATOMIC_ACQUIRE, "agent");
            xb_add(&bar[XB_XGEN(b.x)], 1u);
            asm volatile("s_waitcnt vmcnt(0)" ::: "memory");
        } else {
            XB_SPIN(xb_ld(&bar[XB_XGEN(b.x)]) == gen, bar);
            __builtin_amdgcn_fence(__ATOMIC_ACQUIRE, "agent");
            asm volatile("s_waitcnt vmcnt(0)" ::: "memory");
        }
    }
    __syncthreads();
}

#ifndef MK_SINGLE
#define MK_SINGLE 1
#endif
constexpr int NPHASES = 23;
#ifndef REP_MASK
#define REP_MASK 0
#endif
#ifndef NSYNC_REP
#define NSYNC_REP 1
#endif
#ifndef EN_ALL
#define EN_ALL 1
#endif
#ifndef EN_P0
#define EN_P0 EN_ALL
#endif
#ifndef EN_NORM
#define EN_NORM EN_ALL
#endif
#ifndef EN_GEMM
#define EN_GEMM (EN_ALL ? 15 : 0)
#endif
#ifndef EN_MLSTM
#define EN_MLSTM EN_ALL
#endif
#ifndef EN_SGU
#define EN_SGU EN_ALL
#endif
#ifndef EN_COMB
#define EN_COMB EN_ALL
#endif
#ifndef EN_ATTN
#define EN_ATTN EN_ALL
#endif
#ifndef EN_FINAL
#define EN_FINAL EN_ALL
#endif
__global__ void __launch_bounds__(NTHREADS, 2) fwd_kernel(Args a_unused) {
    extern __shared__ __attribute__((aligned(16))) unsigned char lds_raw[];
    LAS unsigned char* lds = (LAS unsigned char*)lds_raw;
    cg::grid_group grid = cg::this_grid();
    unsigned char* ws = KA(ws);
    const int G = gridDim.x, c = blockIdx.x;
    float* Hx = KA(out); float* Hc = (float*)(ws + WS_HC);
    bf16_t* A0 = (bf16_t*)(ws + WS_A0); bf16_t* A1 = (bf16_t*)(ws + WS_A1); bf16_t* BIG = (bf16_t*)(ws + WS_BIG);
    float* Hdir = (float*)(ws + WS_A0);
    const float* mod = (const float*)(ws + WS_MOD);
    float* gates = (float*)(ws + WS_GATES);
    const int lo = KA(ph_lo), hi = KA(ph_hi);
    volatile LAS unsigned* barst = (volatile LAS unsigned*)(lds + LDS_BYTES - 16);
    if (threadIdx.x < 2) barst[threadIdx.x] = 0u;
    __syncthreads();
    XcdBarrier bar = xcd_barrier_post((unsigned*)(ws + WS_CTL), barst);
    enum { K_P0, K_NORM, K_NORMG, K_SWIGLU, K_RESID, K_PLAIN, K_QKV, K_MIX0, K_COMB, K_ATTN, K_FINAL };
    for (int ph = lo; ph < hi; ++ph) {
        const int layer = ph >= 12 ? 1 : 0;
        const int lp = ph >= 12 ? ph - 12 : ph - 1;
        const float* modl = mod + (size_t)layer * 9 * 9216;
        int kind = K_P0, M = MT, gi = 0, ffn = 0, Kd = 1024; float coef = 1.f;
        const bf16_t* Aop = A0; const bf16_t* Wop = nullptr;
        const float* bxp = Hx; const float* bcp = Hc;
        if (ph == 0) kind = K_P0;
        else if (ph == 22) kind = K_FINAL;
        else if (lp == 0) { kind = K_NORM; gi = 0; if (layer == 0) { bxp = KA(x); bcp = KA(ctx); } }
        else if (lp == 1) { kind = K_SWIGLU; ffn = layer * 2; }
        else if (lp == 2) { kind = K_RESID; Aop = BIG; Wop = (const bf16_t*)(ws + WS_WOUT + (size_t)(layer * 2) * SZ_WOUT); Kd = 2816; gi = 2; coef = 0.5f; if (layer == 0) { bxp = KA(x); bcp = KA(ctx); } }
        else if (layer == 0) {
            if (lp == 3) { kind = K_NORMG; gi = 3; }
            else if (lp == 4) kind = K_PLAIN;
            else if (lp == 5) kind = K_MIX0;
            else if (lp == 6) kind = K_COMB;
            else if (lp == 7) { kind = K_RESID; Aop = A1; Wop = (const bf16_t*)(ws + WS_WEOUT); gi = 5; }
            else if (lp == 8) { kind = K_NORM; gi = 6; }
            else if (lp == 9) { kind = K_SWIGLU; ffn = 1; }
            else { kind = K_RESID; Aop = BIG; Wop = (const bf16_t*)(ws + WS_WOUT + SZ_WOUT); Kd = 2816; gi = 8; coef = 0.5f; }
        } else {
            if (lp == 3) { kind = K_NORM; gi = 3; }
            else if (lp == 4) kind = K_QKV;
            else if (lp == 5) kind = K_ATTN;
            else if (lp == 6) { kind = K_RESID; Aop = A1; Wop = (const bf16_t*)(ws + WS_WOOUT); gi = 5; M = MX; }
            else if (lp == 7) { kind = K_NORM; gi = 6; M = MX; }
            else if (lp == 8) { kind = K_SWIGLU; ffn = 3; M = MX; }
            else { kind = K_RESID; Aop = BIG; Wop = (const bf16_t*)(ws + WS_WOUT + 3 * SZ_WOUT); Kd = 2816; gi = 8; coef = 0.5f; M = MX; }
        }
        const int nrep = ((REP_MASK >> kind) & 1) ? 2 : 1;
        for (int rep = 0; rep < nrep; ++rep) {
        if (rep == 1) { if (kind == K_RESID) { bxp = Hx; bcp = Hc; coef = 0.f; } __syncthreads(); }
        if (kind == K_P0) { if (EN_P0) p0_phase(lds); }
        else if (kind == K_NORM) { if (EN_NORM) norm_phase<false>(lds, bxp, bcp, A0, modl, gi, gi + 1, M, nullptr, nullptr, nullptr); }
        else if (kind == K_NORMG) { if (EN_NORM) norm_phase<true>(lds, Hx, Hc, A0, modl, gi, gi + 1, M, (const float*)(ws + WS_WG), KA(mlstm_gate_b), gates); }
        else if (kind == K_SWIGLU) { if (EN_GEMM & 1) { pg8::Gemm g{A0, (const bf16_t*)(ws + WS_WIN + (size_t)ffn * SZ_WIN), M, 5632, 1024}; pg8::StaticOrder S; S.init(M, 5632, G, c); pg8::EpiSwiglu E{BIG};
            pg8::gemm_phase<pg8::EpiSwiglu, pg8::StaticOrder, true, true>(lds, g, S, E); } }
        else if (kind == K_RESID) { if (EN_GEMM & 2) { pg8::Gemm g{Aop, Wop, M, 1024, Kd}; pg8::StaticOrder S; S.init(M, 1024, G, c); pg8::EpiResid E{bxp, bcp, Hx, Hc, modl + gi * 1024, coef};
            pg8::gemm_phase<pg8::EpiResid, pg8::StaticOrder, true, true>(lds, g, S, E); } }
        else if (kind == K_PLAIN) { if (EN_GEMM & 4) { pg8::Gemm g{A0, (const bf16_t*)(ws + WS_WEIN), MT, NEV, 1024}; pg8::StaticOrder S; S.init(MT, NEV, G, c); pg8::EpiPlain E{BIG, NEV};
            pg8::gemm_phase<pg8::EpiPlain, pg8::StaticOrder, true, true>(lds, g, S, E); } }
        else if (kind == K_QKV) { if (EN_GEMM & 8) { pg8::Gemm g{A0, (const bf16_t*)(ws + WS_WQKV), MT, NQKV, 1024}; pg8::StaticOrder S; S.init(MT, NQKV, G, c); pg8::EpiQKV E{BIG, (const float*)(ws + WS_ROPE)};
            pg8::gemm_phase<pg8::EpiQKV, pg8::StaticOrder, true, true>(lds, g, S, E); } }
        else if (kind == K_MIX0) { if (EN_MLSTM && (rep == 0 || !(REP_MASK & 0x10000))) mlstm_phase(lds, BIG, gates, KA(mlstm_conv), Hdir); if (EN_SGU && (rep == 0 || (REP_MASK & 0x10000))) sgu_phase(lds, BIG, KA(sgu_norm), KA(sgu_ws), KA(sgu_b), A1); }
        else if (kind == K_COMB) { if (EN_COMB) combine_phase(Hdir, BIG, KA(mlstm_norm), A1); }
        else if (kind == K_ATTN) { if (EN_ATTN) attn_phase(lds, BIG, KA(attn_sink), A1); }
        else { if (EN_FINAL) final_phase(Hx, KA(final_norm)); }
        }
        if (ph + 1 < hi) {
            if (ph == 0) {
                __syncthreads();
                if (threadIdx.x < 64) { __builtin_amdgcn_fence(__ATOMIC_RELEASE, "agent"); asm volatile("s_waitcnt vmcnt(0)" ::: "memory"); }
                grid.sync();
                if (threadIdx.x < 64) { __builtin_amdgcn_fence(__ATOMIC_ACQUIRE, "agent"); asm volatile("s_waitcnt vmcnt(0)" ::: "memory"); }
                __syncthreads();
            } else {
                for (int srep = 0; srep < NSYNC_REP; ++srep) xcd_barrier(bar);
            }
        }
    }
}

extern "C" void kernel_launch(void* const* d_in, const int* in_sizes, int n_in, void* d_out, int out_size, void* d_ws, size_t ws_size, hipStream_t stream) {
    static int grid = 0;
    if (grid == 0) {
        if (n_in != 20 || out_size != MX * D || ws_size < WS_END) { fprintf(stderr, "kernel_launch: unexpected problem (n_in %d out %d ws %zu need %zu)\n", n_in, out_size, ws_size, (size_t)WS_END); grid = -1; return; }
        int dev = 0, cus = 0, per_cu = 0;
        hipGetDevice(&dev);
        hipDeviceGetAttribute(&cus, hipDeviceAttributeMultiprocessorCount, dev);
        hipFuncSetAttribute((const void*)fwd_kernel, hipFuncAttributeMaxDynamicSharedMemorySize, LDS_BYTES);
        hipOccupancyMaxActiveBlocksPerMultiprocessor(&per_cu, (const void*)fwd_kernel, NTHREADS, LDS_BYTES);
        if (per_cu < 1) { fprintf(stderr, "kernel_launch: occupancy query says %d blocks per CU\n", per_cu); grid = -1; return; }
        grid = cus;
    }
    if (grid < 0) return;
    if (hipMemsetAsync((char*)d_ws + WS_CTL, 0, CTL_BYTES, stream) != hipSuccess) { fprintf(stderr, "kernel_launch: memset failed\n"); return; }
    Args a{};
#ifdef DBG_MEMSET
    hipMemsetAsync(d_ws, 0, WS_END, stream); hipMemsetAsync(d_out, 0, (size_t)out_size * 4, stream);
#endif
    a.x = (const float*)d_in[0]; a.c = (const float*)d_in[1]; a.ctx = (const float*)d_in[2]; a.c_ctx = (const float*)d_in[3]; a.ada_w = (const float*)d_in[4]; a.ada_b = (const float*)d_in[5];
    a.ffn_w_in = (const float*)d_in[6]; a.ffn_w_out = (const float*)d_in[7]; a.even_w_in = (const float*)d_in[8]; a.even_w_out = (const float*)d_in[9];
    a.mlstm_conv = (const float*)d_in[10]; a.mlstm_gate_b = (const float*)d_in[11]; a.mlstm_norm = (const float*)d_in[12]; a.sgu_norm = (const float*)d_in[13]; a.sgu_ws = (const float*)d_in[14]; a.sgu_b = (const float*)d_in[15];
    a.odd_w_qkv = (const float*)d_in[16]; a.odd_w_out = (const float*)d_in[17]; a.attn_sink = (const float*)d_in[18]; a.final_norm = (const float*)d_in[19];
    a.out = (float*)d_out; a.ws = (unsigned char*)d_ws;
#if MK_SINGLE
    a.ph_lo = 0; a.ph_hi = NPHASES;
    { void* args[] = {&a}; hipError_t e = hipLaunchCooperativeKernel((const void*)fwd_kernel, dim3(grid), dim3(NTHREADS), args, LDS_BYTES, stream);
      if (e != hipSuccess) fprintf(stderr, "cooperative launch failed: %s\n", hipGetErrorString(e)); }
#else
    for (int p = 0; p < NPHASES; ++p) { a.ph_lo = p; a.ph_hi = p + 1; void* args[] = {&a};
        hipError_t e = hipLaunchCooperativeKernel((const void*)fwd_kernel, dim3(grid), dim3(NTHREADS), args, LDS_BYTES, stream);
        if (e != hipSuccess) { fprintf(stderr, "launch %d failed: %s\n", p, hipGetErrorString(e)); break; } }
#endif
}
```

Measured before the change: 2.522 ms.

## Split mLSTM conv/q-k prep into separate phase and prefetch chunks

Moves the causal conv + SiLU computation of mLSTM q/k out of the per-direction scan into a new grid-wide prep phase (run alongside the SGU work), storing q, k and transposed k tiles in workspace so both scan directions reuse them instead of recomputing. The scan now prefetches the next chunk's q, v and gates into registers during the current chunk, handles reversed direction via mirrored masks instead of reversed loads, and stores per-direction outputs in bf16. It also replaces the first cooperative grid.sync with the custom XCD barrier and tweaks the barrier polling loop. This adds an extra phase and barrier plus extra workspace traffic in exchange for removing duplicated conv work and hiding load latency.

```diff
diff --git a/kernel.hip b/kernel.hip
--- a/kernel.hip
+++ b/kernel.hip
@@ -185,7 +185,10 @@
 constexpr size_t WS_GATES = WS_ROPE + 8192;
 constexpr size_t WS_HC = WS_GATES + (size_t)MT * 16 * 4;
 constexpr size_t WS_A0 = ((WS_HC + (size_t)MC * D * 4 + 255) / 256) * 256;
-constexpr size_t WS_A1 = WS_A0 + (size_t)2 * MT * 512 * 4;
+constexpr size_t WS_QC = WS_A0 + (size_t)MT * D * 2;
+constexpr size_t WS_KC = WS_QC + (size_t)MT * 512 * 2;
+constexpr size_t WS_KCT = WS_KC + (size_t)MT * 512 * 2;
+constexpr size_t WS_A1 = WS_KCT + (size_t)576 * 128 * 128 * 2;
 constexpr size_t WS_BIG = WS_A1 + (size_t)MT * D * 2;
 constexpr size_t WS_CTL = WS_BIG + (size_t)MT * 3072 * 2;
 constexpr size_t CTL_BYTES = 16384;
@@ -448,31 +451,90 @@
     if (GATES) __syncthreads();
 }
 
-__device__ __forceinline__ void mlstm_phase(LAS unsigned char* lds, const bf16_t* P, const float* gates, const float* convw, float* Hdir) {
+__device__ __forceinline__ void qkprep_phase(LAS unsigned char* lds, const bf16_t* P, const float* convw, bf16_t* Qc, bf16_t* Kc, bf16_t* KcT) {
+    int tid_ = threadIdx.x; asm volatile("" : "+v"(tid_)); const int tid = tid_;
+    constexpr int LD = 136;
+    LAS bf16_t* Tt = (LAS bf16_t*)lds;
+    LAS float* cw = (LAS float*)(lds + 34816);
+    const int seg = tid & 15;
+    for (int unit = blockIdx.x; unit < 576; unit += gridDim.x) {
+        const int h = unit & 3, gc = unit >> 2, n = gc % 18, b = gc / 18;
+        const int sbase = n < 2 ? MX + b * CTXL : b * SEQ, T = n < 2 ? CTXL : SEQ, t0 = n < 2 ? n * 128 : (n - 2) * 128;
+        for (int i = tid; i < 768; i += NTHREADS) { const int qk = i / 384, j = (i % 384) >> 7, ch = i & 127; cw[i] = convw[j * 1024 + qk * 512 + h * 128 + ch]; }
+        __syncthreads();
+#pragma unroll 1
+        for (int it = 0; it < 4; ++it) {
+            const int l = (tid + NTHREADS * it) >> 4;
+            const int tin = t0 + l;
+            const size_t R = (size_t)(sbase + tin);
+            const bf16_t* pr = P + R * NEV + h * 128 + seg * 8;
+            const u32x4 z = (u32x4){0u, 0u, 0u, 0u};
+#pragma unroll
+            for (int qk = 0; qk < 2; ++qk) {
+                const bf16_t* pp = pr + qk * 512;
+                const u32x4 c0 = *(const u32x4*)pp; const u32x4 pv = tin > 0 ? *(const u32x4*)(pp - NEV) : z; const u32x4 nx = tin < T - 1 ? *(const u32x4*)(pp + NEV) : z;
+                float y[8];
+#pragma unroll
+                for (int hf = 0; hf < 2; ++hf) {
+                    const f32x4 w0 = *(const LAS f32x4*)(cw + (qk * 3 + 0) * 128 + seg * 8 + 4 * hf), w1 = *(const LAS f32x4*)(cw + (qk * 3 + 1) * 128 + seg * 8 + 4 * hf), w2v = *(const LAS f32x4*)(cw + (qk * 3 + 2) * 128 + seg * 8 + 4 * hf);
+                    y[4 * hf + 0] = w0[0] * bflo(pv[2 * hf]) + w1[0] * bflo(c0[2 * hf]) + w2v[0] * bflo(nx[2 * hf]);
+                    y[4 * hf + 1] = w0[1] * bfhi(pv[2 * hf]) + w1[1] * bfhi(c0[2 * hf]) + w2v[1] * bfhi(nx[2 * hf]);
+                    y[4 * hf + 2] = w0[2] * bflo(pv[2 * hf + 1]) + w1[2] * bflo(c0[2 * hf + 1]) + w2v[2] * bflo(nx[2 * hf + 1]);
+                    y[4 * hf + 3] = w0[3] * bfhi(pv[2 * hf + 1]) + w1[3] * bfhi(c0[2 * hf + 1]) + w2v[3] * bfhi(nx[2 * hf + 1]);
+                }
+                const float scl = qk ? 0.08838834764831845f : 1.f;
+                u32x4 o;
+#pragma unroll
+                for (int w2 = 0; w2 < 4; ++w2) o[w2] = pk2(silu_f(y[2 * w2]) * scl, silu_f(y[2 * w2 + 1]) * scl);
+                *(u32x4*)((qk ? Kc : Qc) + R * 512 + h * 128 + seg * 8) = o;
+                if (qk) {
+#pragma unroll
+                    for (int w2 = 0; w2 < 4; ++w2) { Tt[(seg * 8 + 2 * w2) * LD + l] = (bf16_t)(o[w2] & 0xffffu); Tt[(seg * 8 + 2 * w2 + 1) * LD + l] = (bf16_t)(o[w2] >> 16); }
+                }
+            }
+        }
+        __syncthreads();
+#pragma unroll
+        for (int it = 0; it < 4; ++it) { const int i = tid + NTHREADS * it; const int d = i >> 4, sg = i & 15;
+            *(u32x4*)(KcT + ((size_t)unit * 128 + d) * 128 + sg * 8) = *(const LAS u32x4*)(Tt + d * LD + sg * 8); }
+        __syncthreads();
+    }
+}
+
+__device__ __forceinline__ void mlstm_phase(LAS unsigned char* lds, const bf16_t* P, const float* gates, const bf16_t* Qc, const bf16_t* Kc, const bf16_t* KcT, bf16_t* Hdir) {
     int tid_ = threadIdx.x; asm volatile("" : "+v"(tid_)); const int tid = tid_, lane = tid & 63, wid = __builtin_amdgcn_readfirstlane(tid >> 6), r = lane & 15, q = lane >> 4;
     constexpr int LD = 136, LDB = LD * 2;
     constexpr int OFF_Q = 0, OFF_K = 34816, OFF_KT = 69632, OFF_VT = 104448, OFF_VW = 113152, OFF_CT = 121856, OFF_SC = 130560;
     LAS bf16_t* Qs = (LAS bf16_t*)(lds + OFF_Q); LAS bf16_t* Ks = (LAS bf16_t*)(lds + OFF_K); LAS bf16_t* Kt = (LAS bf16_t*)(lds + OFF_KT);
     LAS bf16_t* Vt = (LAS bf16_t*)(lds + OFF_VT); LAS bf16_t* Vw = (LAS bf16_t*)(lds + OFF_VW); LAS bf16_t* Ct = (LAS bf16_t*)(lds + OFF_CT);
     LAS float* sc = (LAS float*)(lds + OFF_SC);
-    LAS float* rowf = sc; LAS float* dmb = sc + 128; LAS float* inter = sc + 256; LAS float* wl = sc + 384; LAS float* en = sc + 512; LAS float* qn = sc + 640; LAS float* nvec = sc + 768; LAS float* misc = sc + 896; LAS float* cw = sc + 1024;
-    const int seg = tid & 15;
+    LAS float* rowf = sc; LAS float* dmb = sc + 128; LAS float* inter = sc + 256; LAS float* wl = sc + 384; LAS float* en = sc + 512; LAS float* qn = sc + 640; LAS float* nvec = sc + 768; LAS float* misc = sc + 896;
     for (int unit = blockIdx.x; unit < 256; unit += gridDim.x) {
         const int es = unit & 3, dir = (unit >> 2) & 1, h = (unit >> 3) & 3, b = unit >> 5;
-        for (int i = tid; i < 768; i += NTHREADS) { const int qk = i / 384, j = (i % 384) >> 7, ch = i & 127; cw[i] = convw[j * 1024 + qk * 512 + h * 128 + ch]; }
         for (int i = tid; i < 32 * LD / 2; i += NTHREADS) ((LAS unsigned*)Ct)[i] = 0u;
         if (tid < 128) nvec[tid] = 0.f;
         f32x4 Cacc[2]; Cacc[0] = (f32x4){0.f, 0.f, 0.f, 0.f}; Cacc[1] = Cacc[0];
         float m_state = 0.f;
+        u32x4 pq[4], pvv; float pgi[2], pgf[2];
+        const unsigned voffq = (unsigned)(((tid >> 4) * 512 + (tid & 15) * 8) * 2), vofft = (unsigned)(((tid >> 4) * 128 + (tid & 15) * 8) * 2);
+#define MLSTM_CHUNK_INFO(ci_, n_, gc_, rb_) do { if ((ci_) < 2) n_ = dir ? 1 - (ci_) : (ci_); else n_ = dir ? 19 - (ci_) : (ci_); gc_ = b * 18 + n_; rb_ = n_ < 2 ? MX + b * CTXL + n_ * 128 : b * SEQ + (n_ - 2) * 128; } while (0)
+#define MLSTM_PREFETCH(ci_) do { int n2, gc2, rb2; MLSTM_CHUNK_INFO(ci_, n2, gc2, rb2); \
+            const bf16_t* qg = Qc + (size_t)rb2 * 512 + h * 128; (void)gc2; \
+            _Pragma("unroll") for (int it = 0; it < 4; ++it) { \
+                pq[it] = *(const u32x4*)((const char*)(qg + it * 16384) + voffq); } \
+            pvv = *(const u32x4*)(P + (size_t)(rb2 + (tid >> 2)) * NEV + 1024 + h * 128 + es * 32 + (tid & 3) * 8); \
+            if (wid == 0) { _Pragma("unroll") for (int hf = 0; hf < 2; ++hf) { const int l = lane + 64 * hf; const int R = rb2 + (dir ? 127 - l : l); \
+                pgi[hf] = gates[(size_t)R * 16 + dir * 8 + h]; pgf[hf] = gates[(size_t)R * 16 + dir * 8 + 4 + h]; } } } while (0)
+        MLSTM_PREFETCH(0);
         __syncthreads();
         for (int ci = 0; ci < 18; ++ci) {
-            int cc, sbase, T;
-            if (ci < 2) { cc = dir ? 1 - ci : ci; sbase = MX + b * CTXL; T = CTXL; } else { cc = dir ? 17 - ci : ci - 2; sbase = b * SEQ; T = SEQ; }
+            int wc_ = wid, dc_ = dir; asm volatile("" : "+s"(wc_), "+s"(dc_)); const int widc = wc_, dirc = dc_;
+            int n, gc, rbase;
+            MLSTM_CHUNK_INFO(ci, n, gc, rbase);
             if (wid == 0) {
                 float ig[2], bc[2];
 #pragma unroll
-                for (int hf = 0; hf < 2; ++hf) { const int l = lane + 64 * hf; const int R = sbase + cc * 128 + (dir ? 127 - l : l);
-                    ig[hf] = gates[(size_t)R * 16 + dir * 8 + h]; const float fg = gates[(size_t)R * 16 + dir * 8 + 4 + h];
+                for (int hf = 0; hf < 2; ++hf) { ig[hf] = pgi[hf]; const float fg = pgf[hf];
                     bc[hf] = fminf(fg, 0.f) - log1pf(expf(-fabsf(fg))); }
 #pragma unroll
                 for (int off = 1; off < 64; off <<= 1) { const float t0 = __shfl_up(bc[0], off), t1 = __shfl_up(bc[1], off); if (lane >= off) { bc[0] += t0; bc[1] += t1; } }
@@ -488,66 +550,35 @@
                 const float m_new = fmaxf(g + m_state, mloc);
                 const float dec = expf(g + m_state - m_new);
                 const float mt0 = bc[0] + fmaxf(m_state, p0), mt1 = bc[1] + fmaxf(m_state, p1);
-                rowf[lane] = bc[0] - mt0; rowf[lane + 64] = bc[1] - mt1;
-                dmb[lane] = d0; dmb[lane + 64] = d1;
-                inter[lane] = expf(bc[0] + m_state - mt0); inter[lane + 64] = expf(bc[1] + m_state - mt1);
-                wl[lane] = expf(a0 - m_new); wl[lane + 64] = expf(a1 - m_new);
-                en[lane] = expf(-mt0); en[lane + 64] = expf(-mt1);
+                const int i0 = dir ? 127 - lane : lane, i1 = dir ? 63 - lane : lane + 64;
+                rowf[i0] = bc[0] - mt0; rowf[i1] = bc[1] - mt1;
+                dmb[i0] = d0; dmb[i1] = d1;
+                inter[i0] = expf(bc[0] + m_state - mt0); inter[i1] = expf(bc[1] + m_state - mt1);
+                wl[i0] = expf(a0 - m_new); wl[i1] = expf(a1 - m_new);
+                en[i0] = expf(-mt0); en[i1] = expf(-mt1);
                 if (lane == 0) misc[0] = dec;
                 m_state = m_new;
             }
-#pragma unroll 1
-            for (int it = 0; it < 4; ++it) {
-                const int l = (tid + NTHREADS * it) >> 4;
-                const int tin = cc * 128 + (dir ? 127 - l : l);
-                const bf16_t* pr = P + (size_t)(sbase + tin) * NEV + h * 128 + seg * 8;
-                const u32x4 z = (u32x4){0u, 0u, 0u, 0u};
-                {
-                    const u32x4 c0 = *(const u32x4*)pr; const u32x4 pv = tin > 0 ? *(const u32x4*)(pr - NEV) : z; const u32x4 nx = tin < T - 1 ? *(const u32x4*)(pr + NEV) : z;
-                    float y[8];
-#pragma unroll
-                    for (int hf = 0; hf < 2; ++hf) {
-                        const f32x4 w0 = *(const LAS f32x4*)(cw + 0 * 128 + seg * 8 + 4 * hf), w1 = *(const LAS f32x4*)(cw + 1 * 128 + seg * 8 + 4 * hf), w2v = *(const LAS f32x4*)(cw + 2 * 128 + seg * 8 + 4 * hf);
-                        y[4 * hf + 0] = w0[0] * bflo(pv[2 * hf]) + w1[0] * bflo(c0[2 * hf]) + w2v[0] * bflo(nx[2 * hf]);
-                        y[4 * hf + 1] = w0[1] * bfhi(pv[2 * hf]) + w1[1] * bfhi(c0[2 * hf]) + w2v[1] * bfhi(nx[2 * hf]);
-                        y[4 * hf + 2] = w0[2] * bflo(pv[2 * hf + 1]) + w1[2] * bflo(c0[2 * hf + 1]) + w2v[2] * bflo(nx[2 * hf + 1]);
-                        y[4 * hf + 3] = w0[3] * bfhi(pv[2 * hf + 1]) + w1[3] * bfhi(c0[2 * hf + 1]) + w2v[3] * bfhi(nx[2 * hf + 1]);
-                    }
-                    u32x4 o;
-#pragma unroll
-                    for (int w2 = 0; w2 < 4; ++w2) o[w2] = pk2(silu_f(y[2 * w2]), silu_f(y[2 * w2 + 1]));
-                    *(LAS u32x4*)(Qs + l * LD + seg * 8) = o;
-                }
-                {
-                    const bf16_t* pk = pr + 512;
-                    const u32x4 c0 = *(const u32x4*)pk; const u32x4 pv = tin > 0 ? *(const u32x4*)(pk - NEV) : z; const u32x4 nx = tin < T - 1 ? *(const u32x4*)(pk + NEV) : z;
-                    float y[8];
-#pragma unroll
-                    for (int hf = 0; hf < 2; ++hf) {
-                        const f32x4 w0 = *(const LAS f32x4*)(cw + 3 * 128 + seg * 8 + 4 * hf), w1 = *(const LAS f32x4*)(cw + 4 * 128 + seg * 8 + 4 * hf), w2v = *(const LAS f32x4*)(cw + 5 * 128 + seg * 8 + 4 * hf);
-                        y[4 * hf + 0] = w0[0] * bflo(pv[2 * hf]) + w1[0] * bflo(c0[2 * hf]) + w2v[0] * bflo(nx[2 * hf]);
-                        y[4 * hf + 1] = w0[1] * bfhi(pv[2 * hf]) + w1[1] * bfhi(c0[2 * hf]) + w2v[1] * bfhi(nx[2 * hf]);
-                        y[4 * hf + 2] = w0[2] * bflo(pv[2 * hf + 1]) + w1[2] * bflo(c0[2 * hf + 1]) + w2v[2] * bflo(nx[2 * hf + 1]);
-                        y[4 * hf + 3] = w0[3] * bfhi(pv[2 * hf + 1]) + w1[3] * bfhi(c0[2 * hf + 1]) + w2v[3] * bfhi(nx[2 * hf + 1]);
-                    }
-                    u32x4 o;
-#pragma unroll
-                    for (int w2 = 0; w2 < 4; ++w2) { o[w2] = pk2(silu_f(y[2 * w2]) * 0.08838834764831845f, silu_f(y[2 * w2 + 1]) * 0.08838834764831845f);
-                        Kt[(seg * 8 + 2 * w2) * LD + l] = (bf16_t)(o[w2] & 0xffffu); Kt[(seg * 8 + 2 * w2 + 1) * LD + l] = (bf16_t)(o[w2] >> 16); }
-                    *(LAS u32x4*)(Ks + l * LD + seg * 8) = o;
-                }
-            }
+            u32x4 pk[4], pt[4];
+            { const bf16_t* kg = Kc + (size_t)rbase * 512 + h * 128; const bf16_t* tg = KcT + (size_t)(gc * 4 + h) * 128 * 128;
+#pragma unroll
+              for (int it = 0; it < 4; ++it) pk[it] = *(const u32x4*)((const char*)(kg + it * 16384) + voffq);
+#pragma unroll
+              for (int it = 0; it < 4; ++it) pt[it] = *(const u32x4*)((const char*)(tg + it * 4096) + vofft); }
+#pragma unroll
+            for (int it = 0; it < 4; ++it) { const int i = tid + NTHREADS * it; const int row = i >> 4, sg = i & 15; *(LAS u32x4*)(Qs + row * LD + sg * 8) = pq[it]; }
+#pragma unroll
+            for (int it = 0; it < 4; ++it) { const int i = tid + NTHREADS * it; const int row = i >> 4, sg = i & 15; *(LAS u32x4*)(Ks + row * LD + sg * 8) = pk[it]; }
             __syncthreads();
             const float dec = misc[0];
             {
-                const int l = tid >> 2, sg = tid & 3;
-                const int tin = cc * 128 + (dir ? 127 - l : l);
-                const u32x4 vv = *(const u32x4*)(P + (size_t)(sbase + tin) * NEV + 1024 + h * 128 + es * 32 + sg * 8);
-                const float w = wl[l];
+                const int t = tid >> 2, sg = tid & 3;
+                const u32x4 vv = pvv;
+                const float w = wl[t];
 #pragma unroll
                 for (int w2 = 0; w2 < 4; ++w2) {
-                    Vt[(sg * 8 + 2 * w2) * LD + l] = (bf16_t)(vv[w2] & 0xffffu); Vt[(sg * 8 + 2 * w2 + 1) * LD + l] = (bf16_t)(vv[w2] >> 16);
-                    Vw[(sg * 8 + 2 * w2) * LD + l] = f2bf(bflo(vv[w2]) * w); Vw[(sg * 8 + 2 * w2 + 1) * LD + l] = f2bf(bfhi(vv[w2]) * w);
+                    Vt[(sg * 8 + 2 * w2) * LD + t] = (bf16_t)(vv[w2] & 0xffffu); Vt[(sg * 8 + 2 * w2 + 1) * LD + t] = (bf16_t)(vv[w2] >> 16);
+                    Vw[(sg * 8 + 2 * w2) * LD + t] = f2bf(bflo(vv[w2]) * w); Vw[(sg * 8 + 2 * w2 + 1) * LD + t] = f2bf(bfhi(vv[w2]) * w);
                 }
             }
             f32x4 sacc[8];
@@ -558,7 +589,7 @@
 #pragma unroll
                 for (int jb = 0; jb < 8; ++jb) {
                     sacc[jb] = (f32x4){0.f, 0.f, 0.f, 0.f};
-                    if (jb <= wid) {
+                    if (dirc ? (jb >= widc) : (jb <= widc)) {
 #pragma unroll
                         for (int ks = 0; ks < 4; ++ks) sacc[jb] = mfma16(af[ks], ldsfrag(lds + OFF_K + (16 * jb + r) * LDB + (32 * ks + 8 * q) * 2), sacc[jb]);
                     }
@@ -575,20 +606,24 @@
                 s += __shfl_xor(s, 1); s += __shfl_xor(s, 2);
                 if (part == 0) qn[t] = s;
             }
+#pragma unroll
+            for (int it = 0; it < 4; ++it) { const int i = tid + NTHREADS * it; *(LAS u32x4*)(Kt + (i >> 4) * LD + (i & 15) * 8) = pt[it]; }
             __syncthreads();
             LAS bf16_t* Ss = Ks;
             float rs[4] = {0.f, 0.f, 0.f, 0.f};
             {
                 const f32x4 rf = *(const LAS f32x4*)(rowf + 16 * wid + 4 * q);
+                const int zb = dirc ? ((widc & 1) ? widc - 1 : -1) : ((widc & 1) ? -1 : widc + 1);
 #pragma unroll
                 for (int jb = 0; jb < 8; ++jb) {
-                    if (jb <= wid) {
+                    if (dirc ? (jb >= widc) : (jb <= widc)) {
                         const int s = 16 * jb + r; const float dm = dmb[s];
 #pragma unroll
                         for (int reg = 0; reg < 4; ++reg) { const int t = 16 * wid + 4 * q + reg;
-                            const float v = (s <= t) ? sacc[jb][reg] * __expf(rf[reg] + dm) : 0.f;
+                            const bool ok = dirc ? (s >= t) : (s <= t);
+                            const float v = ok ? sacc[jb][reg] * __expf(rf[reg] + dm) : 0.f;
                             rs[reg] += v; Ss[t * LD + s] = f2bf(v); }
-                    } else if (jb == wid + 1 && !(wid & 1)) {
+                    } else if (jb == zb) {
 #pragma unroll
                         for (int reg = 0; reg < 4; ++reg) Ss[(16 * wid + 4 * q + reg) * LD + 16 * jb + r] = 0;
                     }
@@ -597,7 +632,7 @@
                 for (int reg = 0; reg < 4; ++reg) { rs[reg] += __shfl_xor(rs[reg], 1); rs[reg] += __shfl_xor(rs[reg], 2); rs[reg] += __shfl_xor(rs[reg], 4); rs[reg] += __shfl_xor(rs[reg], 8); }
             }
             {
-                const int nks = (wid >> 1) + 1;
+                const int kh = widc >> 1;
                 const f32x4 it4 = *(const LAS f32x4*)(inter + 16 * wid + 4 * q), qn4 = *(const LAS f32x4*)(qn + 16 * wid + 4 * q), en4 = *(const LAS f32x4*)(en + 16 * wid + 4 * q);
                 bf16x8 qf[4];
 #pragma unroll
@@ -607,7 +642,7 @@
                     f32x4 a1 = (f32x4){0.f, 0.f, 0.f, 0.f}, a2 = a1;
 #pragma unroll
                     for (int ks = 0; ks < 4; ++ks) {
-                        if (ks < nks) a1 = mfma16(ldsfrag(lds + OFF_K + (16 * wid + r) * LDB + (32 * ks + 8 * q) * 2), ldsfrag(lds + OFF_VT + (16 * nt + r) * LDB + (32 * ks + 8 * q) * 2), a1);
+                        if (dirc ? (ks >= kh) : (ks <= kh)) a1 = mfma16(ldsfrag(lds + OFF_K + (16 * wid + r) * LDB + (32 * ks + 8 * q) * 2), ldsfrag(lds + OFF_VT + (16 * nt + r) * LDB + (32 * ks + 8 * q) * 2), a1);
                         a2 = mfma16(qf[ks], ldsfrag(lds + OFF_CT + (16 * nt + r) * LDB + (32 * ks + 8 * q) * 2), a2);
                     }
 #pragma unroll
@@ -615,11 +650,13 @@
                         const int t = 16 * wid + 4 * q + reg;
                         const float den = rs[reg] + it4[reg] * qn4[reg];
                         const float hv = (a1[reg] + it4[reg] * a2[reg]) / fmaxf(fabsf(den), en4[reg]);
-                        const int R = sbase + cc * 128 + (dir ? 127 - t : t);
-                        Hdir[((size_t)dir * MT + R) * 512 + h * 128 + es * 32 + 16 * nt + r] = hv;
+                        Hdir[((size_t)dir * MT + rbase + t) * 512 + h * 128 + es * 32 + 16 * nt + r] = f2bf(hv);
                     }
                 }
             }
+            asm volatile("" ::: "memory");
+            if (ci + 1 < 18) MLSTM_PREFETCH(ci + 1);
+            asm volatile("" ::: "memory");
             {
                 bf16x8 kf[4];
 #pragma unroll
@@ -705,22 +742,26 @@
     }
 }
 
-__device__ __forceinline__ void combine_phase(const float* Hdir, const bf16_t* P, const float* mnorm, bf16_t* A1) {
+__device__ __forceinline__ void combine_phase(const bf16_t* Hdir, const bf16_t* P, const float* mnorm, bf16_t* A1) {
     int tid_ = threadIdx.x; asm volatile("" : "+v"(tid_)); const int tid = tid_, lane = tid & 63, wid = __builtin_amdgcn_readfirstlane(tid >> 6);
     for (int R = blockIdx.x * 8 + wid; R < MT; R += gridDim.x * 8) {
         const int col = lane * 8;
-        const float* p0 = Hdir + (size_t)R * 512 + col; const float* p1 = Hdir + ((size_t)MT + R) * 512 + col;
-        const f32x4 a0 = *(const f32x4*)p0 + *(const f32x4*)p1, a1 = *(const f32x4*)(p0 + 4) + *(const f32x4*)(p1 + 4);
-        float ss = (a0[0] * a0[0] + a0[1] * a0[1]) + (a0[2] * a0[2] + a0[3] * a0[3]) + (a1[0] * a1[0] + a1[1] * a1[1]) + (a1[2] * a1[2] + a1[3] * a1[3]);
+        const u32x4 h0 = *(const u32x4*)(Hdir + (size_t)R * 512 + col), h1 = *(const u32x4*)(Hdir + ((size_t)MT + R) * 512 + col);
+        float a[8];
+#pragma unroll
+        for (int k = 0; k < 4; ++k) { a[2 * k] = bflo(h0[k]) + bflo(h1[k]); a[2 * k + 1] = bfhi(h0[k]) + bfhi(h1[k]); }
+        float ss = 0.f;
+#pragma unroll
+        for (int k = 0; k < 8; ++k) ss += a[k] * a[k];
         ss += __shfl_xor(ss, 1); ss += __shfl_xor(ss, 2); ss += __shfl_xor(ss, 4); ss += __shfl_xor(ss, 8);
         const float rstd = 1.0f / sqrtf(ss * (1.f / 128.f) + EPS);
         const f32x4 m0 = *(const f32x4*)(mnorm + col), m1 = *(const f32x4*)(mnorm + col + 4);
         const u32x4 ov = *(const u32x4*)(P + (size_t)R * NEV + 1536 + col);
         u32x4 w;
-        w.x = pk2(sigmoid_f(bflo(ov[0])) * a0[0] * rstd * m0[0], sigmoid_f(bfhi(ov[0])) * a0[1] * rstd * m0[1]);
-        w.y = pk2(sigmoid_f(bflo(ov[1])) * a0[2] * rstd * m0[2], sigmoid_f(bfhi(ov[1])) * a0[3] * rstd * m0[3]);
-        w.z = pk2(sigmoid_f(bflo(ov[2])) * a1[0] * rstd * m1[0], sigmoid_f(bfhi(ov[2])) * a1[1] * rstd * m1[1]);
-        w.w = pk2(sigmoid_f(bflo(ov[3])) * a1[2] * rstd * m1[2], sigmoid_f(bfhi(ov[3])) * a1[3] * rstd * m1[3]);
+        w.x = pk2(sigmoid_f(bflo(ov[0])) * a[0] * rstd * m0[0], sigmoid_f(bfhi(ov[0])) * a[1] * rstd * m0[1]);
+        w.y = pk2(sigmoid_f(bflo(ov[1])) * a[2] * rstd * m0[2], sigmoid_f(bfhi(ov[1])) * a[3] * rstd * m0[3]);
+        w.z = pk2(sigmoid_f(bflo(ov[2])) * a[4] * rstd * m1[0], sigmoid_f(bfhi(ov[2])) * a[5] * rstd * m1[1]);
+        w.w = pk2(sigmoid_f(bflo(ov[3])) * a[6] * rstd * m1[2], sigmoid_f(bfhi(ov[3])) * a[7] * rstd * m1[3]);
         *(u32x4*)(A1 + (size_t)R * D + col) = w;
     }
 }
@@ -855,9 +896,10 @@
     const unsigned G = gridDim.x * gridDim.y * gridDim.z;
     unsigned sum, cnt, mine, sp = 0u;
     for (;;) {
-        sum = 0u; cnt = 0u; mine = 0u;
-#pragma unroll
-        for (unsigned j = 0; j < 16; ++j) { const unsigned c = xb_ld(&bar[XB_XCNT(j)]); sum += c; cnt += (c > 0u) ? 1u : 0u; mine = (j == x) ? c : mine; }
+        sum = 0u; cnt = 0u;
+#pragma unroll 1
+        for (unsigned j = 0; j < 16; ++j) { const unsigned c = xb_ld(&bar[XB_XCNT(j)]); sum += c; cnt += (c > 0u) ? 1u : 0u; }
+        mine = xb_ld(&bar[XB_XCNT(x)]);
         if (sum == G) break;
         __builtin_amdgcn_s_sleep(1);
         if ((++sp & 255u) == 0u) { if (xb_ld(&bar[XB_TMO])) break; if (sp > XB_SPIN_CAP) { atomicAdd(&bar[XB_TMO], 1u); break; } }
@@ -897,9 +939,15 @@
 #ifndef MK_SINGLE
 #define MK_SINGLE 1
 #endif
-constexpr int NPHASES = 23;
+constexpr int NPHASES = 24;
+#ifndef EN_PREP
+#define EN_PREP 1
+#endif
 #ifndef REP_MASK
 #define REP_MASK 0
+#endif
+#ifndef USE_CG_FIRST
+#define USE_CG_FIRST 0
 #endif
 #ifndef NSYNC_REP
 #define NSYNC_REP 1
@@ -939,7 +987,7 @@
     const int G = gridDim.x, c = blockIdx.x;
     float* Hx = KA(out); float* Hc = (float*)(ws + WS_HC);
     bf16_t* A0 = (bf16_t*)(ws + WS_A0); bf16_t* A1 = (bf16_t*)(ws + WS_A1); bf16_t* BIG = (bf16_t*)(ws + WS_BIG);
-    float* Hdir = (float*)(ws + WS_A0);
+    bf16_t* Hdir = (bf16_t*)(ws + WS_A0);
     const float* mod = (const float*)(ws + WS_MOD);
     float* gates = (float*)(ws + WS_GATES);
     const int lo = KA(ph_lo), hi = KA(ph_hi);
@@ -947,27 +995,28 @@
     if (threadIdx.x < 2) barst[threadIdx.x] = 0u;
     __syncthreads();
     XcdBarrier bar = xcd_barrier_post((unsigned*)(ws + WS_CTL), barst);
-    enum { K_P0, K_NORM, K_NORMG, K_SWIGLU, K_RESID, K_PLAIN, K_QKV, K_MIX0, K_COMB, K_ATTN, K_FINAL };
+    enum { K_P0, K_NORM, K_NORMG, K_SWIGLU, K_RESID, K_PLAIN, K_QKV, K_MIX0, K_COMB, K_ATTN, K_FINAL, K_PREP };
     for (int ph = lo; ph < hi; ++ph) {
-        const int layer = ph >= 12 ? 1 : 0;
-        const int lp = ph >= 12 ? ph - 12 : ph - 1;
+        const int layer = ph >= 13 ? 1 : 0;
+        const int lp = ph >= 13 ? ph - 13 : ph - 1;
         const float* modl = mod + (size_t)layer * 9 * 9216;
         int kind = K_P0, M = MT, gi = 0, ffn = 0, Kd = 1024; float coef = 1.f;
         const bf16_t* Aop = A0; const bf16_t* Wop = nullptr;
         const float* bxp = Hx; const float* bcp = Hc;
         if (ph == 0) kind = K_P0;
-        else if (ph == 22) kind = K_FINAL;
+        else if (ph == 23) kind = K_FINAL;
         else if (lp == 0) { kind = K_NORM; gi = 0; if (layer == 0) { bxp = KA(x); bcp = KA(ctx); } }
         else if (lp == 1) { kind = K_SWIGLU; ffn = layer * 2; }
         else if (lp == 2) { kind = K_RESID; Aop = BIG; Wop = (const bf16_t*)(ws + WS_WOUT + (size_t)(layer * 2) * SZ_WOUT); Kd = 2816; gi = 2; coef = 0.5f; if (layer == 0) { bxp = KA(x); bcp = KA(ctx); } }
         else if (layer == 0) {
             if (lp == 3) { kind = K_NORMG; gi = 3; }
             else if (lp == 4) kind = K_PLAIN;
-            else if (lp == 5) kind = K_MIX0;
-            else if (lp == 6) kind = K_COMB;
-            else if (lp == 7) { kind = K_RESID; Aop = A1; Wop = (const bf16_t*)(ws + WS_WEOUT); gi = 5; }
-            else if (lp == 8) { kind = K_NORM; gi = 6; }
-            else if (lp == 9) { kind = K_SWIGLU; ffn = 1; }
+            else if (lp == 5) kind = K_PREP;
+            else if (lp == 6) kind = K_MIX0;
+            else if (lp == 7) kind = K_COMB;
+            else if (lp == 8) { kind = K_RESID; Aop = A1; Wop = (const bf16_t*)(ws + WS_WEOUT); gi = 5; }
+            else if (lp == 9) { kind = K_NORM; gi = 6; }
+            else if (lp == 10) { kind = K_SWIGLU; ffn = 1; }
             else { kind = K_RESID; Aop = BIG; Wop = (const bf16_t*)(ws + WS_WOUT + SZ_WOUT); Kd = 2816; gi = 8; coef = 0.5f; }
         } else {
             if (lp == 3) { kind = K_NORM; gi = 3; }
@@ -992,13 +1041,14 @@
             pg8::gemm_phase<pg8::EpiPlain, pg8::StaticOrder, true, true>(lds, g, S, E); } }
         else if (kind == K_QKV) { if (EN_GEMM & 8) { pg8::Gemm g{A0, (const bf16_t*)(ws + WS_WQKV), MT, NQKV, 1024}; pg8::StaticOrder S; S.init(MT, NQKV, G, c); pg8::EpiQKV E{BIG, (const float*)(ws + WS_ROPE)};
             pg8::gemm_phase<pg8::EpiQKV, pg8::StaticOrder, true, true>(lds, g, S, E); } }
-        else if (kind == K_MIX0) { if (EN_MLSTM && (rep == 0 || !(REP_MASK & 0x10000))) mlstm_phase(lds, BIG, gates, KA(mlstm_conv), Hdir); if (EN_SGU && (rep == 0 || (REP_MASK & 0x10000))) sgu_phase(lds, BIG, KA(sgu_norm), KA(sgu_ws), KA(sgu_b), A1); }
+        else if (kind == K_PREP) { if (EN_MLSTM && EN_PREP) qkprep_phase(lds, BIG, KA(mlstm_conv), (bf16_t*)(ws + WS_QC), (bf16_t*)(ws + WS_KC), (bf16_t*)(ws + WS_KCT)); if (EN_SGU) sgu_phase(lds, BIG, KA(sgu_norm), KA(sgu_ws), KA(sgu_b), A1); }
+        else if (kind == K_MIX0) { if (EN_MLSTM) mlstm_phase(lds, BIG, gates, (const bf16_t*)(ws + WS_QC), (const bf16_t*)(ws + WS_KC), (const bf16_t*)(ws + WS_KCT), Hdir); }
         else if (kind == K_COMB) { if (EN_COMB) combine_phase(Hdir, BIG, KA(mlstm_norm), A1); }
         else if (kind == K_ATTN) { if (EN_ATTN) attn_phase(lds, BIG, KA(attn_sink), A1); }
         else { if (EN_FINAL) final_phase(Hx, KA(final_norm)); }
         }
         if (ph + 1 < hi) {
-            if (ph == 0) {
+            if (ph == 0 && USE_CG_FIRST) {
                 __syncthreads();
                 if (threadIdx.x < 64) { __builtin_amdgcn_fence(__ATOMIC_RELEASE, "agent"); asm volatile("s_waitcnt vmcnt(0)" ::: "memory"); }
                 grid.sync();
```

Result: faster. 2.435 ms (-3.5%).
